# Performance work log

Measured on AMD Instinct MI355X. Metric: run time of the kernel, lower is better.

The kernel has to match this reference:

```python
"""Hybrid diffusion / flow-matching backbone: DEPTH layers over latent tokens with an un-noised context prefix.

Inputs:  x (BATCH, SEQ, D_MODEL) noisy latent tokens on a grid of width GRID_W (row = t // GRID_W, col = t % GRID_W)
         c (BATCH, D_MODEL) per-sample conditioning vector
         ctx (BATCH, CTX_LEN, D_MODEL) context tokens (no grid, no position)
         c_ctx (D_MODEL,) learned constant conditioning vector for context tokens
         plus per-layer weights (stacked over layers).
Output:  (BATCH, SEQ, D_MODEL) latent stream after DEPTH layers.

Even layers: one combined projection -> [windowed GQA with sink logits + 2-D axial rotary] || [bidirectional
multi-scale retention, chunkwise-recurrent], concatenated -> one output projection.
Odd layers: bidirectional Hyena order-2 gated long convolution (implicit filters, FFT).
Every layer: macaron half-step SwiGLU before and after the token mixer; sandwich RMSNorm with adaLN
shift/scale/gate on every sub-layer. Context and latent tokens share all layer weights.
"""
import math
import jax
import jax.numpy as jnp
from jax import lax
import numpy as np

D_MODEL = 1024
BATCH = 4
SEQ = 4096
DEPTH = 4

GRID_W = 64
CTX_LEN = 256
F32 = jnp.float32
EPS = 1e-6
NEG = -1e30
N_MOD = 9
FFN_RESIDUAL = 0.5
D_FF = 256 * math.ceil(8 * D_MODEL / 3 / 256)
HEAD_DIM = 64
A_Q_HEADS = D_MODEL // (2 * HEAD_DIM)
A_KV_HEADS = max(1, A_Q_HEADS // 4)
WINDOW = 128
BLOCK = 128
ROPE_BASE = 10000.0
R_DIM = 64
R_HEADS = D_MODEL // (2 * R_DIM)
R_CHUNK = 128
R_MIN_EXP = 5.0
A_Q_W = A_Q_HEADS * HEAD_DIM
A_KV_W = A_KV_HEADS * HEAD_DIM
R_W = R_HEADS * R_DIM
Q_WIDTHS = (A_Q_W, R_W, R_W)
KV_WIDTHS = (A_KV_W, A_KV_W, R_W, R_W)
Q_SIDE = sum(Q_WIDTHS)
IN_W = Q_SIDE + sum(KV_WIDTHS)
MIX_W = A_Q_W + R_W
HY_EMB = 33
HY_ORDER = 64
HY_SHORT = 3
HY_MAX_DECAY = math.log(1e-2) / 0.3
HY_MIN_DECAY = math.log(1e-2) / 1.5
N_EVEN = (DEPTH + 1) // 2
N_ODD = DEPTH // 2


def rmsnorm(x, g):
    xf = x.astype(F32)
    y = xf * lax.rsqrt(jnp.mean(xf * xf, -1, keepdims=True) + EPS)
    return (y * g.astype(F32)).astype(x.dtype)


def adaln_in(x, g, m, i):
    return rmsnorm(x, g) * (1.0 + m[:, :, 3 * i + 1]) + m[:, :, 3 * i]


def adaln_out(x, y, g, m, i, w):
    return x + w * m[:, :, 3 * i + 2] * rmsnorm(y, g)


def swiglu(h, w_gate, w_up, w_down):
    return (jax.nn.silu(h @ w_gate) * (h @ w_up)) @ w_down


def macaron_half(s, m, i, g_pre, g_post, w_gate, w_up, w_down):
    h = adaln_in(s, g_pre, m, i)
    return adaln_out(s, swiglu(h, w_gate, w_up, w_down), g_post, m, i, FFN_RESIDUAL)


def split_cols(z, widths):
    idx = np.cumsum(widths)[:-1].tolist()
    return jnp.split(z, idx, axis=-1)


def heads(a, d):
    return a.reshape(a.shape[0], a.shape[1], -1, d)


def axial_rope(L):
    n_rows = L // GRID_W
    row = jnp.repeat(jnp.arange(n_rows, dtype=F32), GRID_W)
    col = jnp.tile(jnp.arange(GRID_W, dtype=F32), n_rows)
    nf = HEAD_DIM // 4
    inv = ROPE_BASE ** (-jnp.arange(nf, dtype=F32) / nf)
    ang = jnp.concatenate([row[:, None] * inv, col[:, None] * inv], -1)
    return jnp.cos(ang), jnp.sin(ang)


def line_rope(L, d):
    inv = ROPE_BASE ** (-jnp.linspace(0.0, 1.0, d // 2, dtype=F32))
    ang = jnp.arange(L, dtype=F32)[:, None] * inv
    return jnp.cos(ang), jnp.sin(ang)


def apply_rope(x, cos, sin):
    half = x.shape[-1] // 2
    x1, x2 = x[..., :half], x[..., half:]
    c, s = cos[None, :, None], sin[None, :, None]
    return jnp.concatenate([x1 * c - x2 * s, x1 * s + x2 * c], -1).astype(x.dtype)


def window_attention(q, k, v, kc, vc, sink):
    '''Latent queries: one softmax over latent keys with |i-j| <= WINDOW, all context keys, and a sink.
    q: (B, L, Hq, dh); k, v: (B, L, Hkv, dh); kc, vc: (B, C, Hkv, dh); sink: (Hq,). Returns (B, L, Hq*dh).'''
    Bn, L, Hq, dh = q.shape
    G = k.shape[2]
    R = Hq // G
    nb = L // BLOCK
    T = BLOCK
    qb = q.reshape(Bn, nb, T, G, R, dh)
    pad = ((0, 0), (T, T), (0, 0), (0, 0))
    kp = jnp.pad(k, pad).reshape(Bn, nb + 2, T, G, dh)
    vp = jnp.pad(v, pad).reshape(Bn, nb + 2, T, G, dh)
    kb = jnp.concatenate([kp[:, :-2], kp[:, 1:-1], kp[:, 2:]], axis=2)
    vb = jnp.concatenate([vp[:, :-2], vp[:, 1:-1], vp[:, 2:]], axis=2)
    qi = jnp.arange(T)[:, None]
    kj = jnp.arange(3 * T)[None, :]
    kpos = jnp.arange(nb)[:, None, None] * T - T + kj
    valid = (jnp.abs(kj - T - qi) <= WINDOW)[None] & (kpos >= 0) & (kpos < L)
    scale = HEAD_DIM ** -0.5
    s_loc = jnp.einsum('bnqgrd,bnkgd->bngrqk', qb, kb).astype(F32) * scale
    s_loc = jnp.where(valid[None, :, None, None], s_loc, NEG)
    s_ctx = jnp.einsum('bnqgrd,bcgd->bngrqc', qb, kc).astype(F32) * scale
    s_sink = jnp.broadcast_to(sink.astype(F32).reshape(G, R)[None, None, :, :, None, None],
                              s_loc.shape[:-1] + (1,))
    p = jax.nn.softmax(jnp.concatenate([s_loc, s_ctx, s_sink], -1), axis=-1).astype(v.dtype)
    o = (jnp.einsum('bngrqk,bnkgd->bnqgrd', p[..., :3 * T], vb)
         + jnp.einsum('bngrqc,bcgd->bnqgrd', p[..., 3 * T:-1], vc))
    return o.reshape(Bn, L, Hq * dh)


def context_attention(qc, kc, vc, sink):
    '''Context queries: softmax over all context keys plus the sink. qc: (B, C, Hq, dh). Returns (B, C, Hq*dh).'''
    Bn, C, Hq, dh = qc.shape
    G = kc.shape[2]
    R = Hq // G
    qg = qc.reshape(Bn, C, G, R, dh)
    s = jnp.einsum('bqgrd,bkgd->bgrqk', qg, kc).astype(F32) * HEAD_DIM ** -0.5
    s_sink = jnp.broadcast_to(sink.astype(F32).reshape(G, R)[None, :, :, None, None], s.shape[:-1] + (1,))
    p = jax.nn.softmax(jnp.concatenate([s, s_sink], -1), axis=-1)[..., :-1].astype(vc.dtype)
    return jnp.einsum('bgrqk,bkgd->bqgrd', p, vc).reshape(Bn, C, Hq * dh)


def retention_chunks(q, k, v, log_g, s0):
    '''Chunkwise-recurrent retention along increasing index:
    o_n = sum_{m<=n} gamma^(n-m) (q_n . k_m) v_m + gamma^(n+1) q_n S0.
    q, k: (B, L, H, dk); v: (B, L, H, dv); log_g: (H,); s0: (B, H, dk, dv) float32.
    Returns o (B, L, H, dv) float32 and the final state (B, H, dk, dv).'''
    Bn, L, H, _ = q.shape
    dv = v.shape[-1]
    n = L // R_CHUNK
    T = R_CHUNK
    idx = jnp.arange(T, dtype=F32)
    diff = idx[:, None] - idx[None, :]
    d_in = jnp.where(diff[None] >= 0, jnp.exp(jnp.maximum(diff, 0.0)[None] * log_g[:, None, None]), 0.0)
    d_q = jnp.exp((idx + 1.0)[None, :] * log_g[:, None])
    d_k = jnp.exp((T - 1.0 - idx)[None, :] * log_g[:, None])
    d_c = jnp.exp(T * log_g)

    def to_chunks(a):
        return a.astype(F32).reshape(Bn, n, T, H, -1).transpose(1, 0, 3, 2, 4)

    def step(S, inp):
        qi, ki, vi = inp
        att = jnp.einsum('bhtd,bhsd->bhts', qi, ki) * d_in
        o = (jnp.einsum('bhts,bhse->bhte', att, vi)
             + jnp.einsum('bhtd,bhde->bhte', qi, S) * d_q[None, :, :, None])
        S = S * d_c[None, :, None, None] + jnp.einsum('bhsd,bhse->bhde', ki * d_k[None, :, :, None], vi)
        return S, o

    S, o = lax.scan(step, s0, (to_chunks(q), to_chunks(k), to_chunks(v)))
    return o.transpose(1, 0, 3, 2, 4).reshape(Bn, L, H, dv), S


def retention_final_state(k, v, log_g):
    L = k.shape[1]
    w = jnp.exp((L - 1.0 - jnp.arange(L, dtype=F32))[:, None] * log_g[None, :])
    return jnp.einsum('bthd,bthe,th->bhde', k.astype(F32), v.astype(F32), w)


def retention_out(o, g):
    o = o * lax.rsqrt(jnp.mean(o * o, -1, keepdims=True) + EPS)
    return o.reshape(o.shape[0], o.shape[1], -1).astype(g.dtype) * jax.nn.silu(g)


def even_mixer(h, hc, w_in, sink, decay_logit, w_out, rope_a, rope_r, ctx_full):
    '''Parallel head groups: windowed GQA (A) and bidirectional retention (B) from one combined
    projection, concatenated into one output projection. h: (B, L, D); hc: (B, C, D).
    Returns latent output and (if ctx_full) context output.'''
    lg_f = jax.nn.log_sigmoid(decay_logit[0].astype(F32))
    lg_b = jax.nn.log_sigmoid(decay_logit[1].astype(F32))
    z = h @ w_in
    aq, rq, rg = split_cols(z[..., :Q_SIDE], Q_WIDTHS)
    ak, av, rk, rv = split_cols(z[..., Q_SIDE:], KV_WIDTHS)
    aq = apply_rope(heads(aq, HEAD_DIM), *rope_a)
    ak = apply_rope(heads(ak, HEAD_DIM), *rope_a)
    av = heads(av, HEAD_DIM)
    rq = apply_rope(heads(rq, R_DIM), *rope_r)
    rk = apply_rope(heads(rk, R_DIM), *rope_r) * R_DIM ** -0.5
    rv = heads(rv, R_DIM)
    if ctx_full:
        zc = hc @ w_in
        aqc, rqc, rgc = split_cols(zc[..., :Q_SIDE], Q_WIDTHS)
        akc, avc, rkc, rvc = split_cols(zc[..., Q_SIDE:], KV_WIDTHS)
    else:
        akc, avc, rkc, rvc = split_cols(hc @ w_in[:, Q_SIDE:], KV_WIDTHS)
    akc, avc = heads(akc, HEAD_DIM), heads(avc, HEAD_DIM)
    rkc, rvc = heads(rkc, R_DIM) * R_DIM ** -0.5, heads(rvc, R_DIM)
    if ctx_full:
        aqc, rqc = heads(aqc, HEAD_DIM), heads(rqc, R_DIM)
        zero = jnp.zeros((hc.shape[0], R_HEADS, R_DIM, R_DIM), F32)
        oc_f, s_f = retention_chunks(rqc, rkc, rvc, lg_f, zero)
        oc_b, s_b = retention_chunks(rqc[:, ::-1], rkc[:, ::-1], rvc[:, ::-1], lg_b, zero)
        yc = jnp.concatenate([context_attention(aqc, akc, avc, sink),
                              retention_out(oc_f + oc_b[:, ::-1], rgc)], -1) @ w_out
    else:
        s_f = retention_final_state(rkc, rvc, lg_f)
        s_b = retention_final_state(rkc[:, ::-1], rvc[:, ::-1], lg_b)
        yc = None
    o_f, _ = retention_chunks(rq, rk, rv, lg_f, s_f)
    o_b, _ = retention_chunks(rq[:, ::-1], rk[:, ::-1], rv[:, ::-1], lg_b, s_b)
    a = window_attention(aq, ak, av, akc, avc, sink)
    y = jnp.concatenate([a, retention_out(o_f + o_b[:, ::-1], rg)], -1) @ w_out
    return y, yc


def hyena_filter(L, f0, fb0, f1, fb1, f2, fb2, f3, freq):
    '''Implicit filters for positions 0..L-1: sin-FFN over sinusoidal features times exponential decay.
    Returns forward (lags 0..L-1) and backward (lags 0..-(L-1)) filters, each (L, D_MODEL).'''
    t = jnp.linspace(0.0, 1.0, L, dtype=F32)[:, None]
    bands = (HY_EMB - 1) // 2
    w = 2.0 * math.pi * jnp.arange(L, dtype=F32)[:, None] / L
    f = jnp.linspace(1e-4, bands - 1, bands, dtype=F32)[None]
    z = jnp.concatenate([t, jnp.cos(f * w), -jnp.sin(f * w)], -1)
    fr = freq.astype(F32)
    a = jnp.sin(fr * (z @ f0.astype(F32) + fb0.astype(F32)))
    a = jnp.sin(fr * (a @ f1.astype(F32) + fb1.astype(F32)))
    a = jnp.sin(fr * (a @ f2.astype(F32) + fb2.astype(F32)))
    k = (a @ f3.astype(F32)).reshape(L, 2, D_MODEL)
    deltas = jnp.abs(jnp.linspace(HY_MIN_DECAY, HY_MAX_DECAY, D_MODEL, dtype=F32))
    k = k * jnp.exp(-t * deltas)[:, None, :]
    return k[:, 0], k[:, 1]


def bidir_fftconv(u, k_f, k_b, bias):
    '''Two-sided long convolution y_n = sum_m u_m k(n - m) + u_n * bias, with k(l) = k_f[l] for l >= 0 and
    k_b[-l] for l < 0, via FFT with zero padding to 2L. u: (B, L, D).'''
    L = u.shape[1]
    k = jnp.concatenate([k_f, jnp.zeros_like(k_f[:1]), k_b[:0:-1]], 0)
    uf = jnp.fft.rfft(u.astype(F32), n=2 * L, axis=1)
    kf = jnp.fft.rfft(k, n=2 * L, axis=0)
    y = jnp.fft.irfft(uf * kf[None], n=2 * L, axis=1)[:, :L]
    return (y + u.astype(F32) * bias.astype(F32)).astype(u.dtype)


def short_conv(z, w, b):
    L = z.shape[1]
    half = HY_SHORT // 2
    zp = jnp.pad(z, ((0, 0), (half, half), (0, 0)))
    return sum(zp[:, i:i + L] * w[i] for i in range(HY_SHORT)) + b


def hyena_mixer(h, w_in, b_in, w_sh, b_sh, f0, fb0, f1, fb1, f2, fb2, f3, freq, bias, w_out):
    '''Hyena order 2 over one sequence h (B, L, D): y = x0 * (k * (x1 * v)), filters generated for L.'''
    L = h.shape[1]
    z = short_conv(h @ w_in + b_in, w_sh, b_sh)
    x0, x1, v = jnp.split(z, 3, axis=-1)
    k_f, k_b = hyena_filter(L, f0, fb0, f1, fb1, f2, fb2, f3, freq)
    y = x0 * bidir_fftconv(v * x1, k_f, k_b, bias)
    return y @ w_out


def setup_inputs(seed: int = 0) -> dict:
    key = jax.random.key(seed)
    ks = iter(jax.random.split(key, 32))
    D = D_MODEL

    def nrm(shape, s):
        return jax.random.normal(next(ks), shape, F32) * s

    expo = jnp.arange(R_HEADS, dtype=F32) + R_MIN_EXP
    decay0 = jnp.log(2.0 ** expo - 1.0)
    return {
        'x': nrm((BATCH, SEQ, D), 1.0),
        'c': nrm((BATCH, D), 1.0),
        'ctx': nrm((BATCH, CTX_LEN, D), 1.0),
        'c_ctx': nrm((D,), 1.0),
        'w_mod': nrm((DEPTH, D, N_MOD * D), 0.5 * D ** -0.5),
        'b_mod': nrm((DEPTH, N_MOD * D), 0.02),
        'norm_pre': 1.0 + nrm((DEPTH, 3, D), 0.02),
        'norm_post': 1.0 + nrm((DEPTH, 3, D), 0.02),
        'ffn_gate': nrm((DEPTH, 2, D, D_FF), D ** -0.5),
        'ffn_up': nrm((DEPTH, 2, D, D_FF), D ** -0.5),
        'ffn_down': nrm((DEPTH, 2, D_FF, D), D_FF ** -0.5),
        'mix_w_in': nrm((N_EVEN, D, IN_W), D ** -0.5),
        'attn_sink': nrm((N_EVEN, A_Q_HEADS), 0.5),
        'ret_decay': decay0 + nrm((N_EVEN, 2, R_HEADS), 0.1),
        'mix_w_out': nrm((N_EVEN, MIX_W, D), MIX_W ** -0.5),
        'hy_w_in': nrm((N_ODD, D, 3 * D), D ** -0.5),
        'hy_b_in': nrm((N_ODD, 3 * D), 0.02),
        'hy_short_w': nrm((N_ODD, HY_SHORT, 3 * D), HY_SHORT ** -0.5),
        'hy_short_b': nrm((N_ODD, 3 * D), 0.02),
        'hy_f0': nrm((N_ODD, HY_EMB, HY_ORDER), HY_EMB ** -0.5),
        'hy_fb0': nrm((N_ODD, HY_ORDER), 0.1),
        'hy_f1': nrm((N_ODD, HY_ORDER, HY_ORDER), HY_ORDER ** -0.5),
        'hy_fb1': nrm((N_ODD, HY_ORDER), 0.1),
        'hy_f2': nrm((N_ODD, HY_ORDER, HY_ORDER), HY_ORDER ** -0.5),
        'hy_fb2': nrm((N_ODD, HY_ORDER), 0.1),
        'hy_f3': nrm((N_ODD, HY_ORDER, 2 * D), 0.05 * HY_ORDER ** -0.5),
        'hy_freq': 1.0 + nrm((N_ODD, HY_ORDER), 0.02),
        'hy_bias': nrm((N_ODD, D), 1.0),
        'hy_w_out': nrm((N_ODD, D, D), D ** -0.5),
    }


def reference(x, c, ctx, c_ctx, w_mod, b_mod, norm_pre, norm_post, ffn_gate, ffn_up, ffn_down,
              mix_w_in, attn_sink, ret_decay, mix_w_out, hy_w_in, hy_b_in, hy_short_w, hy_short_b,
              hy_f0, hy_fb0, hy_f1, hy_fb1, hy_f2, hy_fb2, hy_f3, hy_freq, hy_bias, hy_w_out):
    Bn, L, D = x.shape
    rope_a = axial_rope(L)
    rope_r = line_rope(L, R_DIM)
    sc = jax.nn.silu(c)
    scc = jax.nn.silu(c_ctx)[None]
    last_reader = DEPTH - 1 if (DEPTH - 1) % 2 == 0 else DEPTH - 2
    for l in range(DEPTH):
        ctx_live = l <= last_reader
        ctx_full = l < last_reader
        m = (sc @ w_mod[l] + b_mod[l]).reshape(Bn, 1, N_MOD, D)
        mc = (scc @ w_mod[l] + b_mod[l]).reshape(1, 1, N_MOD, D)
        x = macaron_half(x, m, 0, norm_pre[l, 0], norm_post[l, 0], ffn_gate[l, 0], ffn_up[l, 0], ffn_down[l, 0])
        if ctx_live:
            ctx = macaron_half(ctx, mc, 0, norm_pre[l, 0], norm_post[l, 0],
                               ffn_gate[l, 0], ffn_up[l, 0], ffn_down[l, 0])
        h = adaln_in(x, norm_pre[l, 1], m, 1)
        hc = adaln_in(ctx, norm_pre[l, 1], mc, 1) if ctx_live else None
        if l % 2 == 0:
            e = l // 2
            y, yc = even_mixer(h, hc, mix_w_in[e], attn_sink[e], ret_decay[e], mix_w_out[e],
                               rope_a, rope_r, ctx_full)
        else:
            o = l // 2
            hp = (hy_w_in[o], hy_b_in[o], hy_short_w[o], hy_short_b[o], hy_f0[o], hy_fb0[o], hy_f1[o],
                  hy_fb1[o], hy_f2[o], hy_fb2[o], hy_f3[o], hy_freq[o], hy_bias[o], hy_w_out[o])
            y = hyena_mixer(h, *hp)
            yc = hyena_mixer(hc, *hp) if ctx_full else None
        x = adaln_out(x, y, norm_post[l, 1], m, 1, 1.0)
        x = macaron_half(x, m, 2, norm_pre[l, 2], norm_post[l, 2], ffn_gate[l, 1], ffn_up[l, 1], ffn_down[l, 1])
        if ctx_full:
            ctx = adaln_out(ctx, yc, norm_post[l, 1], mc, 1, 1.0)
            ctx = macaron_half(ctx, mc, 2, norm_pre[l, 2], norm_post[l, 2],
                               ffn_gate[l, 1], ffn_up[l, 1], ffn_down[l, 1])
    return x
```

## Files before the change

### kernel.hip

```cpp
#include <hip/hip_runtime.h>
#include <hip/hip_cooperative_groups.h>
#include <cstdio>
namespace cg = cooperative_groups;

#define LAS __attribute__((address_space(3)))
typedef unsigned short bf16_t;
typedef short bf16x8 __attribute__((ext_vector_type(8)));
typedef float f32x4 __attribute__((ext_vector_type(4)));
typedef unsigned u32x4 __attribute__((ext_vector_type(4)));

constexpr int D = 1024, NB = 4, SEQ = 4096, CL = 256, TL = NB * SEQ, TC = NB * CL, T = TL + TC, DFF = 2816, INW = 2816, HYW = 3072;
constexpr int NMOD = 9;
constexpr float EPS = 1e-6f;
constexpr int NCH = 34;
constexpr int LDS_BYTES = 144 * 1024;

constexpr size_t SZ_WGU = (size_t)2 * DFF * D * 2, SZ_WD = (size_t)D * DFF * 2, SZ_WIN = (size_t)INW * D * 2, SZ_WOUT = (size_t)D * D * 2, SZ_HWIN = (size_t)HYW * D * 2;
constexpr size_t WS_WGU = 0;
constexpr size_t WS_WD = WS_WGU + 8 * SZ_WGU;
constexpr size_t WS_WIN = WS_WD + 8 * SZ_WD;
constexpr size_t WS_WOUT = WS_WIN + 2 * SZ_WIN;
constexpr size_t WS_HWIN = WS_WOUT + 2 * SZ_WOUT;
constexpr size_t WS_HWOUT = WS_HWIN + 2 * SZ_HWIN;
constexpr size_t WS_MOD = WS_HWOUT + 2 * SZ_WOUT;
constexpr size_t WS_ROPE = WS_MOD + (size_t)4 * 5 * NMOD * D * 4;
constexpr size_t WS_XC = WS_ROPE + (size_t)4 * SEQ * 32 * 4;
constexpr size_t WS_H = WS_XC + (size_t)TC * D * 4;
constexpr size_t WS_BIG = WS_H + (size_t)T * D * 2;
constexpr size_t WS_Y = WS_BIG + (size_t)T * HYW * 2;
constexpr size_t WS_MIX = WS_Y + (size_t)T * D * 4;
constexpr size_t SZ_ST = (size_t)NB * NCH * 8 * 4096 * 4;
constexpr size_t WS_ST = WS_MIX + (size_t)T * D * 2;
constexpr size_t SZ_KF = (size_t)(SEQ + CL) * 2 * D * 4;
constexpr size_t WS_KF = WS_ST + 4 * SZ_ST;
constexpr size_t WS_YP = WS_KF + 2 * SZ_KF;
constexpr size_t WS_BAR = WS_YP + (size_t)4 * TC * D * 4;
constexpr size_t WS_END = WS_BAR + 16384;

struct KP { const float* in[29]; float* out; unsigned char* ws; };
extern __shared__ __attribute__((aligned(16))) unsigned char g_smem[];
constexpr int PTAB_OFF = LDS_BYTES - 512;
__device__ __forceinline__ const float* pin_ld(int k) {
    const unsigned long long v = *(volatile LAS unsigned long long*)((LAS unsigned char*)g_smem + PTAB_OFF + 8 * k);
    const unsigned lo = __builtin_amdgcn_readfirstlane((unsigned)v), hi = __builtin_amdgcn_readfirstlane((unsigned)(v >> 32));
    return (const float*)(((unsigned long long)hi << 32) | lo);
}
struct KQ { float* out; unsigned char* ws; };

__device__ __forceinline__ bf16_t f2bf(float f) { unsigned u = __float_as_uint(f); u += 0x7FFFu + ((u >> 16) & 1u); return (bf16_t)(u >> 16); }
__device__ __forceinline__ float bf2f(bf16_t b) { return __uint_as_float(((unsigned)b) << 16); }
__device__ __forceinline__ float silu_f(float x) { return x / (1.0f + __expf(-x)); }
__device__ __forceinline__ int ltid() { int t = threadIdx.x; asm volatile("" : "+v"(t)); return t; }
__device__ __forceinline__ float wave_sum(float v) {
#pragma unroll
    for (int o = 32; o > 0; o >>= 1) v += __shfl_xor(v, o, 64);
    return v;
}


#define XB_TMO      128
#define XB_XCNT(j)  (256  + 64 * (j))
#define XB_XSUB(j)  (1280 + 64 * (j))
#define XB_XGEN(j)  (2304 + 64 * (j))
#define XB_TOP      3328
#define XB_TOPGEN   3392
#define XCD_BAR_WORDS 3456
#define XB_SPIN_CAP (1u << 18)
__device__ __forceinline__ unsigned xb_ld(unsigned* p)              { return __hip_atomic_load(p, __ATOMIC_RELAXED, __HIP_MEMORY_SCOPE_AGENT); }
__device__ __forceinline__ unsigned xb_add(unsigned* p, unsigned v) { return __hip_atomic_fetch_add(p, v, __ATOMIC_RELAXED, __HIP_MEMORY_SCOPE_AGENT); }
__device__ __forceinline__ unsigned xb_xcc_id() { return (unsigned)__builtin_amdgcn_s_getreg((3 << 11) | 20) & 0xFu; }
#define XB_SPIN(cond, bar) do { unsigned _sp = 0; while (cond) { __builtin_amdgcn_s_sleep(1); \
    if ((++_sp & 255u) == 0u) { if (xb_ld(&(bar)[XB_TMO])) break; if (_sp > XB_SPIN_CAP) { atomicAdd(&(bar)[XB_TMO], 1u); break; } } } } while (0)
struct XcdBarrier { unsigned* bar; unsigned x; volatile LAS unsigned* st; };
__device__ __forceinline__ XcdBarrier xcd_barrier_post(unsigned* bar, volatile LAS unsigned* st) {
    XcdBarrier b; b.bar = bar; b.x = xb_xcc_id(); b.st = st;
    if (threadIdx.x == 0) (void)xb_add(&bar[XB_XCNT(b.x)], 1u);
    return b;
}
__device__ __forceinline__ void xcd_barrier_complete(unsigned* bar, unsigned x, unsigned& nloc, unsigned& nx) {
    const unsigned G = gridDim.x * gridDim.y * gridDim.z;
    unsigned sum, cnt, mine, sp = 0u;
    for (;;) {
        sum = 0u; cnt = 0u; mine = 0u;
#pragma unroll
        for (unsigned j = 0; j < 16; ++j) { const unsigned c = xb_ld(&bar[XB_XCNT(j)]); sum += c; cnt += (c > 0u) ? 1u : 0u; mine = (j == x) ? c : mine; }
        if (sum == G) break;
        __builtin_amdgcn_s_sleep(1);
        if ((++sp & 255u) == 0u) { if (xb_ld(&bar[XB_TMO])) break; if (sp > XB_SPIN_CAP) { atomicAdd(&bar[XB_TMO], 1u); break; } }
    }
    nloc = mine > 0u ? mine : 1u; nx = cnt > 0u ? cnt : 1u;
}
__device__ __forceinline__ void xcd_barrier_impl(unsigned* bar, volatile LAS unsigned* st) {
    asm volatile("s_waitcnt vmcnt(0)" ::: "memory");
    __syncthreads();
    if (ltid() == 0) {
        const unsigned x = xb_xcc_id();
        __builtin_amdgcn_s_waitcnt(0);
        unsigned nloc = st[0], nx = st[1];
        if (nloc == 0u) { xcd_barrier_complete(bar, x, nloc, nx); st[0] = nloc; st[1] = nx; }
        const unsigned old = xb_add(&bar[XB_XSUB(x)], 1u);
        const unsigned gen = old / nloc;
        if (old + 1u == (gen + 1u) * nloc) {
            __builtin_amdgcn_fence(__ATOMIC_RELEASE, "agent");
            asm volatile("s_waitcnt vmcnt(0)" ::: "memory");
            const unsigned og = xb_add(&bar[XB_TOP], 1u);
            const unsigned tg = og / nx;
            if (og + 1u == (tg + 1u) * nx) xb_add(&bar[XB_TOPGEN], 1u);
            else XB_SPIN(xb_ld(&bar[XB_TOPGEN]) == tg, bar);
            __builtin_amdgcn_fence(__ATOMIC_ACQUIRE, "agent");
            xb_add(&bar[XB_XGEN(x)], 1u);
            asm volatile("s_waitcnt vmcnt(0)" ::: "memory");
        } else {
            XB_SPIN(xb_ld(&bar[XB_XGEN(x)]) == gen, bar);
            __builtin_amdgcn_fence(__ATOMIC_ACQUIRE, "agent");
            asm volatile("s_waitcnt vmcnt(0)" ::: "memory");
        }
    }
    __syncthreads();
}
#define GRID_BAR() xcd_barrier_impl((unsigned*)(p.ws + WS_BAR), (volatile LAS unsigned*)((LAS unsigned char*)smem + LDS_BYTES - 16))

namespace pg8 {
constexpr int BM = 256, BK = 64, HALF = 128, HTB = HALF * BK * 2, STAGE_BYTES = 8 * HTB, NXCD = 8, WGM = 8;
__host__ __device__ __forceinline__ int lds_byte(int r, int c) { const int st = (r >> 4) * 2 + (c >> 5), rr = r & 15, cc = c & 31, ob = rr * 64 + cc * 2; return st * 1024 + (ob ^ (((ob >> 9) & 1) << 5)); }
__host__ __device__ __forceinline__ void stage_rc(int b, int& R, int& C) { const int st = b / 1024, sb = b % 1024, swz = sb ^ (((sb >> 9) & 1) << 5); R = (st >> 1) * 16 + swz / 64; C = (st & 1) * 32 + (swz % 64) / 2; }
__host__ __device__ __forceinline__ int perm32(int rho) { const int n = rho >> 4, i = rho & 15; return 8 * (i >> 2) + 4 * n + (i & 3); }
struct Unit { int pm, pn; };
struct Gemm { const bf16_t* A; const bf16_t* Bt; int M, N, K, ld; };
struct StaticOrder {
    int nM, nN, nwg, G, c;
    __device__ void init(int M, int N, int G_, int c_) { nM = M / BM; nN = N / BM; nwg = nM * nN; G = G_; c = c_; }
    __device__ bool next(int i, Unit& u) const {
        const long Lx = (long)i * G + c; if (Lx >= nwg) return false;
        int wgid = (int)Lx; { const int q = nwg / NXCD, r = nwg % NXCD, xcd = wgid % NXCD, off = wgid / NXCD; wgid = (xcd < r ? xcd * (q + 1) : r * (q + 1) + (xcd - r) * q) + off; }
        const int nig = WGM * nN, gid = wgid / nig, fm = gid * WGM, gsz = (nM - fm) < WGM ? (nM - fm) : WGM;
        u.pm = fm + ((wgid % nig) % gsz); u.pn = (wgid % nig) / gsz; return true;
    }
};
__device__ __forceinline__ unsigned cvt_pk_bf16(float lo, float hi) { unsigned r; asm volatile("v_cvt_pk_bf16_f32 %0, %1, %2" : "=v"(r) : "v"(lo), "v"(hi)); return r; }

struct EpiF32 {
    static constexpr bool PERM = false;
    float* C; int ldc;
    __device__ __forceinline__ void operator()(const f32x4 (&acc)[2][2][4][2], const Unit& u, int wr, int wc, int fr, int fq) const {
        const int row0 = u.pm * BM + wr * 64 + fr, col0 = u.pn * BM + wc * 32 + 4 * fq;
#pragma unroll
        for (int ai = 0; ai < 2; ++ai)
#pragma unroll
            for (int m = 0; m < 4; ++m) { float* rowp = C + (size_t)(row0 + ai * HALF + m * 16) * ldc + col0;
#pragma unroll
                for (int bj = 0; bj < 2; ++bj)
#pragma unroll
                    for (int n = 0; n < 2; ++n) *(f32x4*)(rowp + bj * HALF + n * 16) = acc[ai][bj][m][n]; }
    }
};
struct EpiBf16 {
    static constexpr bool PERM = true;
    bf16_t* O; int ldc; const float* bias;
    __device__ __forceinline__ void operator()(const f32x4 (&acc)[2][2][4][2], const Unit& u, int wr, int wc, int fr, int fq) const {
        const int row0 = u.pm * BM + wr * 64 + fr; const int col0 = u.pn * BM + wc * 32 + 8 * fq;
        f32x4 bv[2][2];
#pragma unroll
        for (int bj = 0; bj < 2; ++bj)
#pragma unroll
            for (int n = 0; n < 2; ++n) bv[bj][n] = bias ? *(const f32x4*)(bias + col0 + bj * HALF + 4 * n) : (f32x4){0.f, 0.f, 0.f, 0.f};
#pragma unroll
        for (int ai = 0; ai < 2; ++ai)
#pragma unroll
            for (int m = 0; m < 4; ++m) { bf16_t* rowp = O + (size_t)(row0 + ai * HALF + m * 16) * ldc + col0;
#pragma unroll
                for (int bj = 0; bj < 2; ++bj) { f32x4 v0 = acc[ai][bj][m][0] + bv[bj][0], v1 = acc[ai][bj][m][1] + bv[bj][1];
                    u32x4 w; w.x = cvt_pk_bf16(v0[0], v0[1]); w.y = cvt_pk_bf16(v0[2], v0[3]); w.z = cvt_pk_bf16(v1[0], v1[1]); w.w = cvt_pk_bf16(v1[2], v1[3]);
                    *(u32x4*)(rowp + bj * HALF) = w; } }
    }
};
struct EpiSwiGLU {
    static constexpr bool PERM = true;
    bf16_t* O; int ldc;
    __device__ __forceinline__ void operator()(const f32x4 (&acc)[2][2][4][2], const Unit& u, int wr, int wc, int fr, int fq) const {
        const int row0 = u.pm * BM + wr * 64 + fr; const int col0 = u.pn * HALF + wc * 32 + 8 * fq;
#pragma unroll
        for (int ai = 0; ai < 2; ++ai)
#pragma unroll
            for (int m = 0; m < 4; ++m) { bf16_t* rowp = O + (size_t)(row0 + ai * HALF + m * 16) * ldc + col0;
                float v[8];
#pragma unroll
                for (int n = 0; n < 2; ++n)
#pragma unroll
                    for (int j = 0; j < 4; ++j) { const float g = acc[ai][0][m][n][j], up = acc[ai][1][m][n][j]; v[n * 4 + j] = silu_f(g) * up; }
                u32x4 w; w.x = cvt_pk_bf16(v[0], v[1]); w.y = cvt_pk_bf16(v[2], v[3]); w.z = cvt_pk_bf16(v[4], v[5]); w.w = cvt_pk_bf16(v[6], v[7]);
                *(u32x4*)rowp = w; }
    }
};

template <class Epi, class Sched>
__device__ __forceinline__ void gemm_phase(LAS unsigned char* lds, const Gemm g, const Sched& S, const Epi& E) {
    const int tid = ltid(), wid = __builtin_amdgcn_readfirstlane(tid >> 6), lane = tid & 63, wr = wid >> 2, wc = wid & 3, fr = lane & 15, fq = lane >> 4;
    const int K = g.ld, nt = g.K / BK;
    unsigned voffA[2], voffB[2];
#pragma unroll
    for (int i = 0; i < 2; ++i) { int R, C; stage_rc(tid * 16 + i * 8192, R, C); const int Rb = Epi::PERM ? ((R & ~31) + perm32(R & 31)) : R;
        voffA[i] = (unsigned)(R * K + C) * 2u; voffB[i] = (unsigned)(Rb * K + C) * 2u; }
    const size_t kstep = (size_t)(BK * 2);
    const size_t hstep = (size_t)HALF * K * 2;
    const size_t tstep = 2 * hstep;
    const unsigned ldsw = (unsigned)wid * 1024u;
    const int aoff = lds_byte(wr * 64 + fr, fq * 8), boff = lds_byte(wc * 32 + fr, fq * 8);
#define PG8_SA(b, h) (((b) * 2 + (h)) * HTB)
#define PG8_SB(b, h) ((4 + (b) * 2 + (h)) * HTB)
#define PG8_STAGE(bufoff, gbase, voff) do { _Pragma("unroll") for (int _i = 0; _i < 2; ++_i) \
        __builtin_amdgcn_global_load_lds((const unsigned*)((const char*)(gbase) + (voff)[_i]), (LAS unsigned*)(lds + (bufoff) + ldsw + _i * 8192), 16, 0, 0); } while (0)
#define PG8_LDA(dst, b, h) do { _Pragma("unroll") for (int m = 0; m < 4; ++m) _Pragma("unroll") for (int k = 0; k < 2; ++k) dst[m][k] = *(const LAS bf16x8*)(lds + PG8_SA(b, h) + aoff + m * 2048 + k * 1024); } while (0)
#define PG8_LDB(dst, b, h) do { _Pragma("unroll") for (int n = 0; n < 2; ++n) _Pragma("unroll") for (int k = 0; k < 2; ++k) dst[n][k] = *(const LAS bf16x8*)(lds + PG8_SB(b, h) + boff + n * 2048 + k * 1024); } while (0)
#define PG8_MMA(ai, bj, At, Bt) do { __builtin_amdgcn_s_setprio(1); _Pragma("unroll") for (int m = 0; m < 4; ++m) _Pragma("unroll") for (int n = 0; n < 2; ++n) _Pragma("unroll") for (int k = 0; k < 2; ++k) \
        acc[ai][bj][m][n] = __builtin_amdgcn_mfma_f32_16x16x32_bf16(Bt[n][k], At[m][k], acc[ai][bj][m][n], 0, 0, 0); __builtin_amdgcn_s_setprio(0); } while (0)
#define PG8_WAIT_V(n) asm volatile("s_waitcnt vmcnt(" #n ")" ::: "memory")
#define PG8_WAIT_L(n) asm volatile("s_waitcnt lgkmcnt(" #n ")" ::: "memory")
#define PG8_BAR __builtin_amdgcn_s_barrier()
#define PG8_SCHED __builtin_amdgcn_sched_barrier(0)
    Unit cur, nxt; int ui = 0;
    if (!S.next(0, cur)) return;
    f32x4 acc[2][2][4][2];
#pragma unroll
    for (int a = 0; a < 2; ++a)
#pragma unroll
        for (int b = 0; b < 2; ++b)
#pragma unroll
            for (int m = 0; m < 4; ++m)
#pragma unroll
                for (int n = 0; n < 2; ++n) acc[a][b][m][n] = (f32x4){0.f, 0.f, 0.f, 0.f};
    bf16x8 At[4][2], B0[2][2], B1[2][2];
    const char* cA = (const char*)g.A + (size_t)cur.pm * tstep; const char* cB = (const char*)g.Bt + (size_t)cur.pn * tstep;
    PG8_STAGE(PG8_SB(0, 0), cB, voffB); PG8_STAGE(PG8_SA(0, 0), cA, voffA); PG8_STAGE(PG8_SB(0, 1), cB + hstep, voffB); PG8_STAGE(PG8_SA(0, 1), cA + hstep, voffA);
    if (wr == 1) PG8_BAR;
    PG8_WAIT_V(4); PG8_BAR;
    PG8_STAGE(PG8_SB(1, 0), cB + kstep, voffB); PG8_STAGE(PG8_SA(1, 0), cA + kstep, voffA); PG8_STAGE(PG8_SB(1, 1), cB + hstep + kstep, voffB);
    PG8_WAIT_V(6); PG8_BAR;
    for (;;) {
        const bool has_next = S.next(ui + 1, nxt);
        const char* nA = has_next ? (const char*)g.A + (size_t)nxt.pm * tstep : cA; const char* nB = has_next ? (const char*)g.Bt + (size_t)nxt.pn * tstep : cB;
        for (int t = 0; t < nt; t += 2) {
            const bool last = (t == nt - 2);
            const char* a1 = cA + (size_t)(t + 1) * kstep;
            const char* a2 = last ? nA : cA + (size_t)(t + 2) * kstep; const char* b2 = last ? nB : cB + (size_t)(t + 2) * kstep;
            const char* a3 = a2 + kstep; const char* b3 = b2 + kstep;
            PG8_LDB(B0, 0, 0); PG8_SCHED; PG8_LDA(At, 0, 0); PG8_STAGE(PG8_SA(1, 1), a1 + hstep, voffA);
            PG8_WAIT_L(8); PG8_BAR; PG8_WAIT_L(0); PG8_MMA(0, 0, At, B0); PG8_BAR; PG8_SCHED;
            PG8_LDB(B1, 0, 1); PG8_STAGE(PG8_SB(0, 0), b2, voffB);
            PG8_BAR; PG8_WAIT_L(0); PG8_MMA(0, 1, At, B1); PG8_BAR;
            PG8_LDA(At, 0, 1); PG8_STAGE(PG8_SA(0, 0), a2, voffA);
            PG8_BAR; PG8_WAIT_L(0); PG8_MMA(1, 0, At, B0); PG8_BAR; PG8_SCHED;
            PG8_STAGE(PG8_SB(0, 1), b2 + hstep, voffB);
            PG8_WAIT_V(6); PG8_BAR; PG8_MMA(1, 1, At, B1); PG8_BAR;
            PG8_LDB(B0, 1, 0); PG8_SCHED; PG8_LDA(At, 1, 0); PG8_STAGE(PG8_SA(0, 1), a2 + hstep, voffA);
            PG8_WAIT_L(8); PG8_BAR; PG8_WAIT_L(0); PG8_MMA(0, 0, At, B0); PG8_BAR; PG8_SCHED;
            PG8_LDB(B1, 1, 1); PG8_STAGE(PG8_SB(1, 0), b3, voffB);
            PG8_BAR; PG8_WAIT_L(0); PG8_MMA(0, 1, At, B1); PG8_BAR;
            PG8_LDA(At, 1, 1); PG8_STAGE(PG8_SA(1, 0), a3, voffA);
            PG8_BAR; PG8_WAIT_L(0); PG8_MMA(1, 0, At, B0); PG8_BAR; PG8_SCHED;
            PG8_STAGE(PG8_SB(1, 1), b3 + hstep, voffB);
            PG8_WAIT_V(6); PG8_BAR; PG8_MMA(1, 1, At, B1); PG8_BAR;
        }
        E(acc, cur, wr, wc, fr, fq);
        if (!has_next) break;
#pragma unroll
        for (int a = 0; a < 2; ++a)
#pragma unroll
            for (int b = 0; b < 2; ++b)
#pragma unroll
                for (int m = 0; m < 4; ++m)
#pragma unroll
                    for (int n = 0; n < 2; ++n) acc[a][b][m][n] = (f32x4){0.f, 0.f, 0.f, 0.f};
        cur = nxt; cA = nA; cB = nB; ++ui;
    }
    PG8_WAIT_V(0);
    if (wr == 0) PG8_BAR;
    PG8_BAR;
#undef PG8_SA
#undef PG8_SB
#undef PG8_STAGE
#undef PG8_LDA
#undef PG8_LDB
#undef PG8_MMA
#undef PG8_WAIT_V
#undef PG8_WAIT_L
#undef PG8_BAR
#undef PG8_SCHED
}
}

template <class Epi>
__device__ __forceinline__ void run_gemm(unsigned char* smem, const bf16_t* A, const bf16_t* Bt, int M, int N, int K, const Epi& E) {
    pg8::Gemm g{A, Bt, M, N, K, K}; pg8::StaticOrder S; S.init(M, N, (int)gridDim.x, (int)blockIdx.x);
    pg8::gemm_phase<Epi, pg8::StaticOrder>((LAS unsigned char*)smem, g, S, E);
}
__device__ __forceinline__ void run_gemm_f32_split(unsigned char* smem, const bf16_t* A, const bf16_t* Bt, int M, int K, float* Yo, float* YP) {
    for (int part = 0; part < 2; ++part) {
        pg8::Gemm g; pg8::StaticOrder S; pg8::EpiF32 E;
        if (part == 0) { g = pg8::Gemm{A, Bt, TL, D, K, K}; S.init(TL, D, (int)gridDim.x, (int)blockIdx.x); E = pg8::EpiF32{Yo, D}; }
        else {
            if (M <= TL || blockIdx.x >= 64) break;
            const int ks = blockIdx.x >> 4;
            int koff, klen;
            if (K == DFF) { koff = (ks < 2) ? ks * 768 : 1536 + (ks - 2) * 640; klen = (ks < 2) ? 768 : 640; }
            else { klen = K / 4; koff = ks * klen; }
            g = pg8::Gemm{A + (size_t)TL * K + koff, Bt + koff, TC, D, klen, K}; S.init(TC, D, 16, (int)(blockIdx.x & 15)); E = pg8::EpiF32{YP + (size_t)ks * TC * D, D};
        }
        pg8::gemm_phase<pg8::EpiF32, pg8::StaticOrder>((LAS unsigned char*)smem, g, S, E);
        __syncthreads();
    }
}

__device__ __forceinline__ float* xrow(const KQ p, int t) { return t < TL ? p.out + (size_t)t * D : (float*)(p.ws + WS_XC) + (size_t)(t - TL) * D; }
__device__ __forceinline__ int modrow(int t) { return t < TL ? (t >> 12) : 4; }
__device__ __forceinline__ const float* modp(const KQ p, int l, int mr, int idx) { return (const float*)(p.ws + WS_MOD) + ((size_t)(l * 5 + mr) * NMOD + idx) * D; }

__device__ __forceinline__ void p0_setup(const KQ p, float* sm) {
    const int tid = ltid(), bid = blockIdx.x, nb = gridDim.x;
    const int gtid = bid * 512 + tid, gthreads = nb * 512;
    {
        const float4* xs = (const float4*)pin_ld(0); float4* xd = (float4*)p.out;
        for (int i = gtid; i < TL * D / 4; i += gthreads) xd[i] = xs[i];
        const float4* cs = (const float4*)pin_ld(2); float4* cd = (float4*)(p.ws + WS_XC);
        for (int i = gtid; i < TC * D / 4; i += gthreads) cd[i] = cs[i];
    }
    {
        float* rope = (float*)(p.ws + WS_ROPE);
        for (int idx = gtid; idx < SEQ * 32; idx += gthreads) {
            const int t = idx >> 5, i = idx & 31;
            const int ii = i & 15; const float pos = (i < 16) ? (float)(t >> 6) : (float)(t & 63);
            const float invA = powf(10000.0f, -(float)ii / 16.0f);
            const float angA = pos * invA;
            rope[idx] = cosf(angA); rope[SEQ * 32 + idx] = sinf(angA);
            const float ex = (float)i * (1.0f / 31.0f);
            const float invR = powf(10000.0f, -ex);
            const float angR = (float)t * invR;
            rope[2 * SEQ * 32 + idx] = cosf(angR); rope[3 * SEQ * 32 + idx] = sinf(angR);
        }
    }
    {
        float* tile = sm;
        for (int g = bid; g < 20864; g += nb) {
            int j, tl;
            if (g < 16896) { j = g / 704; tl = g % 704; }
            else if (g < 18304) { j = 24 + (g - 16896) / 704; tl = (g - 16896) % 704; }
            else if (g < 18816) { j = 26 + (g - 18304) / 256; tl = (g - 18304) % 256; }
            else if (g < 20352) { j = 28 + (g - 18816) / 768; tl = (g - 18816) % 768; }
            else { j = 30 + (g - 20352) / 256; tl = (g - 20352) % 256; }
            const float* src; bf16_t* dst; int K, N, mode = 0;
            if (j < 8) { src = pin_ld(8) + (size_t)j * D * DFF; dst = (bf16_t*)(p.ws + WS_WGU + (size_t)j * SZ_WGU); K = D; N = DFF; mode = 1; }
            else if (j < 16) { src = pin_ld(9) + (size_t)(j - 8) * D * DFF; dst = (bf16_t*)(p.ws + WS_WGU + (size_t)(j - 8) * SZ_WGU); K = D; N = DFF; mode = 2; }
            else if (j < 24) { src = pin_ld(10) + (size_t)(j - 16) * DFF * D; dst = (bf16_t*)(p.ws + WS_WD + (size_t)(j - 16) * SZ_WD); K = DFF; N = D; }
            else if (j < 26) { src = pin_ld(11) + (size_t)(j - 24) * D * INW; dst = (bf16_t*)(p.ws + WS_WIN + (size_t)(j - 24) * SZ_WIN); K = D; N = INW; mode = 3; }
            else if (j < 28) { src = pin_ld(14) + (size_t)(j - 26) * D * D; dst = (bf16_t*)(p.ws + WS_WOUT + (size_t)(j - 26) * SZ_WOUT); K = D; N = D; }
            else if (j < 30) { src = pin_ld(15) + (size_t)(j - 28) * D * HYW; dst = (bf16_t*)(p.ws + WS_HWIN + (size_t)(j - 28) * SZ_HWIN); K = D; N = HYW; }
            else { src = pin_ld(28) + (size_t)(j - 30) * D * D; dst = (bf16_t*)(p.ws + WS_HWOUT + (size_t)(j - 30) * SZ_WOUT); K = D; N = D; }
            const int ntn = N / 64; const int k0 = (tl / ntn) * 64, n0 = (tl % ntn) * 64;
            __syncthreads();
#pragma unroll
            for (int i = 0; i < 2; ++i) { const int k = i * 32 + (tid >> 4), n4 = (tid & 15) * 4; const float4 v = *(const float4*)(src + (size_t)(k0 + k) * N + n0 + n4);
                tile[k * 65 + n4] = v.x; tile[k * 65 + n4 + 1] = v.y; tile[k * 65 + n4 + 2] = v.z; tile[k * 65 + n4 + 3] = v.w; }
            __syncthreads();
            {
                const int n = tid >> 3, k8 = (tid & 7) * 8; const int gn = n0 + n;
                float sc_ = 1.0f; int row = gn;
                if (mode == 1) row = 256 * (gn >> 7) + (gn & 127);
                else if (mode == 2) row = 256 * (gn >> 7) + 128 + (gn & 127);
                else if (mode == 3) { if (gn < 512 || (gn >= 1792 && gn < 2304)) sc_ = 0.125f; }
                float v[8];
#pragma unroll
                for (int j = 0; j < 8; ++j) v[j] = tile[(k8 + j) * 65 + n] * sc_;
                u32x4 o4; o4.x = pg8::cvt_pk_bf16(v[0], v[1]); o4.y = pg8::cvt_pk_bf16(v[2], v[3]); o4.z = pg8::cvt_pk_bf16(v[4], v[5]); o4.w = pg8::cvt_pk_bf16(v[6], v[7]);
                *(u32x4*)(dst + (size_t)row * K + k0 + k8) = o4;
            }
        }
        __syncthreads();
    }
    {
        float* sc = sm;
        float* red = sm + 5 * 1024;
        for (int i = tid; i < 5 * 1024; i += 512) { const int r = i >> 10, k = i & 1023; const float v = (r < 4) ? pin_ld(1)[r * D + k] : pin_ld(3)[k]; sc[i] = silu_f(v); }
        __syncthreads();
        const int w = tid >> 6, lane = tid & 63;
        for (int it = bid; it < 288; it += nb) {
            const int l = it / 72, c0 = (it % 72) * 128;
            const float* wm = pin_ld(4) + (size_t)l * D * (NMOD * D) + c0 + 2 * lane;
            float a[5][2];
#pragma unroll
            for (int r = 0; r < 5; ++r) { a[r][0] = 0.f; a[r][1] = 0.f; }
            for (int k = w * 128; k < w * 128 + 128; ++k) {
                const float2 wv = *(const float2*)(wm + (size_t)k * (NMOD * D));
#pragma unroll
                for (int r = 0; r < 5; ++r) { const float s = sc[r * 1024 + k]; a[r][0] += s * wv.x; a[r][1] += s * wv.y; }
            }
#pragma unroll
            for (int r = 0; r < 5; ++r) { red[(w * 5 + r) * 128 + 2 * lane] = a[r][0]; red[(w * 5 + r) * 128 + 2 * lane + 1] = a[r][1]; }
            __syncthreads();
            for (int i = tid; i < 5 * 128; i += 512) {
                const int r = i >> 7, c = i & 127; float s = 0.f;
#pragma unroll
                for (int ww = 0; ww < 8; ++ww) s += red[(ww * 5 + r) * 128 + c];
                s += pin_ld(5)[(size_t)l * (NMOD * D) + c0 + c];
                ((float*)(p.ws + WS_MOD))[(size_t)(l * 5 + r) * (NMOD * D) + c0 + c] = s;
            }
            __syncthreads();
        }
    }
    {
        float* z = sm;
        float* a1 = sm + 16 * 36;
        float* a2 = a1 + 16 * 64;
        float* a3 = a2 + 16 * 64;
        float* tl = a3 + 16 * 64;
        const float HMAX = -4.605170185988091f / 0.3f, HMIN = -4.605170185988091f / 1.5f;
        for (int it = bid; it < 544; it += nb) {
            const int o = it / 272, r = it % 272;
            const int Lf = (r < 256) ? SEQ : CL; const int p0 = (r < 256) ? r * 16 : (r - 256) * 16;
            float* kf = (float*)(p.ws + WS_KF + (size_t)o * SZ_KF) + ((r < 256) ? (size_t)0 : (size_t)2 * SEQ * D);
            const float* f0 = pin_ld(19) + (size_t)o * 33 * 64; const float* fb0 = pin_ld(20) + o * 64;
            const float* f1 = pin_ld(21) + (size_t)o * 64 * 64; const float* fb1 = pin_ld(22) + o * 64;
            const float* f2 = pin_ld(23) + (size_t)o * 64 * 64; const float* fb2 = pin_ld(24) + o * 64;
            const float* f3 = pin_ld(25) + (size_t)o * 64 * 2048; const float* fq = pin_ld(26) + o * 64;
            __syncthreads();
            for (int idx = tid; idx < 16 * 33; idx += 512) {
                const int ps = idx / 33, f = idx % 33; const int i = p0 + ps;
                const float tlin = (float)i * (1.0f / (float)(Lf - 1));
                const float w = (6.283185307179586f * (float)i) / (float)Lf;
                float v;
                if (f == 0) { v = tlin; tl[ps] = tlin; }
                else { const int jj = (f - 1) & 15; const float fj = 1e-4f + (float)jj * ((15.0f - 1e-4f) / 15.0f); v = (f <= 16) ? cosf(fj * w) : -sinf(fj * w); }
                z[ps * 36 + f] = v;
            }
            __syncthreads();
            for (int idx = tid; idx < 16 * 64; idx += 512) { const int ps = idx >> 6, oc = idx & 63; float s = fb0[oc];
                for (int f = 0; f < 33; ++f) s += z[ps * 36 + f] * f0[f * 64 + oc];
                a1[idx] = sinf(fq[oc] * s); }
            __syncthreads();
            for (int idx = tid; idx < 16 * 64; idx += 512) { const int ps = idx >> 6, oc = idx & 63; float s = fb1[oc];
                for (int f = 0; f < 64; ++f) s += a1[ps * 64 + f] * f1[f * 64 + oc];
                a2[idx] = sinf(fq[oc] * s); }
            __syncthreads();
            for (int idx = tid; idx < 16 * 64; idx += 512) { const int ps = idx >> 6, oc = idx & 63; float s = fb2[oc];
                for (int f = 0; f < 64; ++f) s += a2[ps * 64 + f] * f2[f * 64 + oc];
                a3[idx] = sinf(fq[oc] * s); }
            __syncthreads();
            for (int q = 0; q < 4; ++q) {
                const int c = tid + 512 * q; const int dir = c >> 10, d = c & 1023;
                float acc[16];
#pragma unroll
                for (int ps = 0; ps < 16; ++ps) acc[ps] = 0.f;
                for (int f = 0; f < 64; ++f) { const float wv = f3[f * 2048 + c];
#pragma unroll
                    for (int ps = 0; ps < 16; ++ps) acc[ps] += a3[ps * 64 + f] * wv; }
                const float delta = fabsf(HMIN + (float)d * ((HMAX - HMIN) / 1023.0f));
#pragma unroll
                for (int ps = 0; ps < 16; ++ps) {
                    const float kvv = acc[ps] * expf(-tl[ps] * delta);
                    if (r < 256) {
                        bf16_t* rk = (bf16_t*)(p.ws + WS_KF + (size_t)o * SZ_KF) + (size_t)d * 8192;
                        const int m = p0 + ps;
                        if (dir == 0) rk[4095 - m] = f2bf(kvv); else if (m > 0) rk[4095 + m] = f2bf(kvv);
                        if (dir == 0 && m == 0) rk[8191] = 0;
                    } else kf[((size_t)dir * Lf + p0 + ps) * D + d] = kvv;
                }
            }
        }
        __syncthreads();
    }
}

__device__ __forceinline__ void rowphase(const KQ p, int Mupd, const float* Y, int lu, int gidx, float wgt, const float* gpost,
                         int Mnext, int ln, const float* gpre, int shidx, int scidx, bf16_t* Hout) {
    const int tid = ltid(), w = tid >> 6, lane = tid & 63;
    const int Mmax = Mupd > Mnext ? Mupd : Mnext;
    for (int t = (blockIdx.x * 8 + w) * 2; t < Mmax; t += gridDim.x * 16) {
        float* xr = xrow(p, t); const int mr = modrow(t);
        float4 xv[2][4];
#pragma unroll
        for (int rr = 0; rr < 2; ++rr)
#pragma unroll
            for (int q = 0; q < 4; ++q) xv[rr][q] = *(const float4*)(xr + rr * D + q * 256 + lane * 4);
        if (Y != nullptr && t < Mupd) {
            float4 yv[2][4]; float ss[2] = {0.f, 0.f};
#pragma unroll
            for (int rr = 0; rr < 2; ++rr)
#pragma unroll
                for (int q = 0; q < 4; ++q) {
                    if (t < TL) yv[rr][q] = *(const float4*)(Y + (size_t)(t + rr) * D + q * 256 + lane * 4);
                    else { const float* yp = (const float*)(p.ws + WS_YP) + (size_t)(t + rr - TL) * D + q * 256 + lane * 4;
                        const float4 a0 = *(const float4*)yp, a1 = *(const float4*)(yp + (size_t)TC * D), a2 = *(const float4*)(yp + (size_t)2 * TC * D), a3 = *(const float4*)(yp + (size_t)3 * TC * D);
                        yv[rr][q] = make_float4(a0.x + a1.x + a2.x + a3.x, a0.y + a1.y + a2.y + a3.y, a0.z + a1.z + a2.z + a3.z, a0.w + a1.w + a2.w + a3.w); }
                    ss[rr] += yv[rr][q].x * yv[rr][q].x + yv[rr][q].y * yv[rr][q].y + yv[rr][q].z * yv[rr][q].z + yv[rr][q].w * yv[rr][q].w; }
            ss[0] = wave_sum(ss[0]); ss[1] = wave_sum(ss[1]);
            const float r0 = rsqrtf(ss[0] * (1.0f / D) + EPS) * wgt, r1 = rsqrtf(ss[1] * (1.0f / D) + EPS) * wgt;
            const float* gm = modp(p, lu, mr, gidx);
#pragma unroll
            for (int q = 0; q < 4; ++q) {
                const float4 g4 = *(const float4*)(gm + q * 256 + lane * 4); const float4 p4 = *(const float4*)(gpost + q * 256 + lane * 4);
                const float cx = g4.x * p4.x, cy = g4.y * p4.y, cz = g4.z * p4.z, cw = g4.w * p4.w;
                xv[0][q].x += r0 * cx * yv[0][q].x; xv[0][q].y += r0 * cy * yv[0][q].y; xv[0][q].z += r0 * cz * yv[0][q].z; xv[0][q].w += r0 * cw * yv[0][q].w;
                xv[1][q].x += r1 * cx * yv[1][q].x; xv[1][q].y += r1 * cy * yv[1][q].y; xv[1][q].z += r1 * cz * yv[1][q].z; xv[1][q].w += r1 * cw * yv[1][q].w;
                *(float4*)(xr + q * 256 + lane * 4) = xv[0][q]; *(float4*)(xr + D + q * 256 + lane * 4) = xv[1][q];
            }
        }
        if (Hout != nullptr && t < Mnext) {
            float ss[2] = {0.f, 0.f};
#pragma unroll
            for (int rr = 0; rr < 2; ++rr)
#pragma unroll
                for (int q = 0; q < 4; ++q) ss[rr] += xv[rr][q].x * xv[rr][q].x + xv[rr][q].y * xv[rr][q].y + xv[rr][q].z * xv[rr][q].z + xv[rr][q].w * xv[rr][q].w;
            ss[0] = wave_sum(ss[0]); ss[1] = wave_sum(ss[1]);
            const float rn[2] = {rsqrtf(ss[0] * (1.0f / D) + EPS), rsqrtf(ss[1] * (1.0f / D) + EPS)};
            const float* sh = modp(p, ln, mr, shidx); const float* sc = modp(p, ln, mr, scidx);
#pragma unroll
            for (int q = 0; q < 4; ++q) {
                const float4 g4 = *(const float4*)(gpre + q * 256 + lane * 4); const float4 s4 = *(const float4*)(sc + q * 256 + lane * 4); const float4 h4 = *(const float4*)(sh + q * 256 + lane * 4);
                const float mx_ = g4.x * (1.0f + s4.x), my_ = g4.y * (1.0f + s4.y), mz_ = g4.z * (1.0f + s4.z), mw_ = g4.w * (1.0f + s4.w);
#pragma unroll
                for (int rr = 0; rr < 2; ++rr) {
                    const float h0 = xv[rr][q].x * rn[rr] * mx_ + h4.x, h1 = xv[rr][q].y * rn[rr] * my_ + h4.y;
                    const float h2 = xv[rr][q].z * rn[rr] * mz_ + h4.z, h3 = xv[rr][q].w * rn[rr] * mw_ + h4.w;
                    uint2 pk; pk.x = pg8::cvt_pk_bf16(h0, h1); pk.y = pg8::cvt_pk_bf16(h2, h3);
                    *(uint2*)(Hout + (size_t)(t + rr) * D + q * 256 + lane * 4) = pk;
                }
            }
        }
    }
}

__device__ __forceinline__ float log_sigmoid(float x) { return -log1pf(expf(-x)); }
__device__ __forceinline__ int chunk_t0(int b, int cidx) { return cidx < 32 ? b * SEQ + cidx * 128 : TL + b * CL + (cidx - 32) * 128; }

__device__ __forceinline__ void m1_rope_states(const KQ p, int e, float* sm) {
    const int tid = ltid(), bid = blockIdx.x, nb = gridDim.x;
    bf16_t* Z = (bf16_t*)(p.ws + WS_BIG);
    const float* rope = (const float*)(p.ws + WS_ROPE);
    for (int idx = bid * 512 + tid; idx < TL * 576; idx += nb * 512) {
        const int t = idx / 576, r = idx % 576; const int hd = r >> 5, i = r & 31;
        const int cb = hd < 16 ? hd * 64 : 1536 + (hd - 16) * 64;
        const int tb = (hd >= 8 && hd < 16) ? 2 : 0; const int pos = t & (SEQ - 1);
        const float c = rope[(size_t)tb * SEQ * 32 + pos * 32 + i], s = rope[(size_t)(tb + 1) * SEQ * 32 + pos * 32 + i];
        bf16_t* zp = Z + (size_t)t * INW + cb + i;
        const float x1 = bf2f(zp[0]), x2 = bf2f(zp[32]);
        zp[0] = f2bf(x1 * c - x2 * s); zp[32] = f2bf(x1 * s + x2 * c);
    }
    float* Ks = sm;
    float* Vs = sm + 128 * 64;
    float* wf = Vs + 128 * 64;
    float* wb = wf + 128;
    float* AF = (float*)(p.ws + WS_ST); float* AB = AF + SZ_ST / 4;
    const float* dec = pin_ld(13) + e * 16;
    for (int it = bid; it < NB * NCH * 8; it += nb) {
        const int h = it & 7, cidx = (it >> 3) % NCH, b = it / (8 * NCH);
        const int t0 = chunk_t0(b, cidx); const bool lat = cidx < 32;
        const float lgf = log_sigmoid(dec[h]), lgb = log_sigmoid(dec[8 + h]);
        __syncthreads();
        if (tid < 128) { wf[tid] = expf(lgf * (float)(127 - tid)); wb[tid] = expf(lgb * (float)tid); }
        const int kc = 1792 + h * 64, vc = 2304 + h * 64;
#pragma unroll
        for (int q = 0; q < 8; ++q) {
            const int idx = tid + 512 * q; const int r = idx >> 5, i = idx & 31;
            bf16_t* zp = Z + (size_t)(t0 + r) * INW + kc + i;
            float x1 = bf2f(zp[0]), x2 = bf2f(zp[32]);
            if (lat) {
                const int pos = (t0 + r) & (SEQ - 1);
                const float c = rope[(size_t)2 * SEQ * 32 + pos * 32 + i], s = rope[(size_t)3 * SEQ * 32 + pos * 32 + i];
                const bf16_t o1 = f2bf(x1 * c - x2 * s), o2 = f2bf(x1 * s + x2 * c);
                zp[0] = o1; zp[32] = o2; x1 = bf2f(o1); x2 = bf2f(o2);
            }
            Ks[r * 64 + i] = x1; Ks[r * 64 + 32 + i] = x2;
        }
#pragma unroll
        for (int q = 0; q < 16; ++q) { const int idx = tid + 512 * q; const int r = idx >> 6, c = idx & 63; Vs[idx] = bf2f(Z[(size_t)(t0 + r) * INW + vc + c]); }
        __syncthreads();
        const int d = tid >> 3, e0 = (tid & 7) * 8;
        float af[8], ab[8];
#pragma unroll
        for (int j = 0; j < 8; ++j) { af[j] = 0.f; ab[j] = 0.f; }
        for (int s = 0; s < 128; ++s) {
            const float kv = Ks[s * 64 + d]; const float kfw = kv * wf[s], kbw = kv * wb[s];
            const float4 v0 = *(const float4*)(Vs + s * 64 + e0), v1 = *(const float4*)(Vs + s * 64 + e0 + 4);
            af[0] += kfw * v0.x; af[1] += kfw * v0.y; af[2] += kfw * v0.z; af[3] += kfw * v0.w; af[4] += kfw * v1.x; af[5] += kfw * v1.y; af[6] += kfw * v1.z; af[7] += kfw * v1.w;
            ab[0] += kbw * v0.x; ab[1] += kbw * v0.y; ab[2] += kbw * v0.z; ab[3] += kbw * v0.w; ab[4] += kbw * v1.x; ab[5] += kbw * v1.y; ab[6] += kbw * v1.z; ab[7] += kbw * v1.w;
        }
        const size_t so = ((size_t)(b * NCH + cidx) * 8 + h) * 4096 + d * 64 + e0;
        *(float4*)(AF + so) = make_float4(af[0], af[1], af[2], af[3]); *(float4*)(AF + so + 4) = make_float4(af[4], af[5], af[6], af[7]);
        *(float4*)(AB + so) = make_float4(ab[0], ab[1], ab[2], ab[3]); *(float4*)(AB + so + 4) = make_float4(ab[4], ab[5], ab[6], ab[7]);
    }
    __syncthreads();
}

__device__ __forceinline__ void m2_scan(const KQ p, int e) {
    float* AF = (float*)(p.ws + WS_ST); float* AB = AF + SZ_ST / 4; float* TF = AB + SZ_ST / 4; float* TB = TF + SZ_ST / 4;
    const float* dec = pin_ld(13) + e * 16;
    for (int idx = blockIdx.x * 512 + ltid(); idx < NB * 8 * 4096; idx += gridDim.x * 512) {
        const int el = idx & 4095, h = (idx >> 12) & 7, b = idx >> 15;
        const float gf = expf(log_sigmoid(dec[h]) * 128.0f), gb = expf(log_sigmoid(dec[8 + h]) * 128.0f);
#define SIDX(c) (((size_t)(b * NCH + (c)) * 8 + h) * 4096 + el)
        const float afc0 = AF[SIDX(32)], afc1 = AF[SIDX(33)], abc0 = AB[SIDX(32)], abc1 = AB[SIDX(33)];
        TF[SIDX(32)] = 0.f; TF[SIDX(33)] = afc0; TB[SIDX(33)] = 0.f; TB[SIDX(32)] = abc1;
        float sf = gf * afc0 + afc1, sb = abc0 + gb * abc1;
        for (int c = 0; c < 32; ++c) { TF[SIDX(c)] = sf; sf = gf * sf + AF[SIDX(c)]; }
        for (int c = 31; c >= 0; --c) { TB[SIDX(c)] = sb; sb = AB[SIDX(c)] + gb * sb; }
#undef SIDX
    }
}

typedef short bf16x4 __attribute__((ext_vector_type(4)));
__device__ __forceinline__ bf16x8 pack8(const f32x4& a, const f32x4& b) {
    u32x4 w; w.x = pg8::cvt_pk_bf16(a[0], a[1]); w.y = pg8::cvt_pk_bf16(a[2], a[3]); w.z = pg8::cvt_pk_bf16(b[0], b[1]); w.w = pg8::cvt_pk_bf16(b[2], b[3]);
    return __builtin_bit_cast(bf16x8, w);
}
__device__ __forceinline__ void m3_outputs(const KQ p, int e, bool ctx_full, unsigned char* smem) {
    const int tid = ltid(), bid = blockIdx.x, nb = gridDim.x;
    const int w = tid >> 6, lane = tid & 63, ln = lane & 15, g4 = lane >> 4;
    const bf16_t* Z = (const bf16_t*)(p.ws + WS_BIG);
    bf16_t* MIX = (bf16_t*)(p.ws + WS_MIX);
    const float* dec = pin_ld(13) + e * 16;
    const float* sink = pin_ld(12) + e * 8;
    const float* TF = (const float*)(p.ws + WS_ST) + 2 * (SZ_ST / 4); const float* TB = TF + SZ_ST / 4;
    const int nchunk = ctx_full ? NCH : 32;
    const int nitems = NB * nchunk * 8;
    bf16_t* Kt = (bf16_t*)smem;
    bf16_t* Vt = Kt + 128 * 72;
    bf16_t* TfT = Vt + 64 * 136;
    bf16_t* TbT = TfT + 64 * 72;
    const int i = 16 * w + ln;
    for (int it = bid; it < 2 * nitems; it += nb) {
        const bool is_attn = it >= nitems; const int ii = is_attn ? it - nitems : it;
        const int h = ii & 7, cidx = (ii >> 3) % nchunk, b = ii / (8 * nchunk);
        const int t0 = chunk_t0(b, cidx); const bool lat = cidx < 32;
        f32x4 O[4];
#pragma unroll
        for (int m = 0; m < 4; ++m) O[m] = (f32x4){0.f, 0.f, 0.f, 0.f};
        if (!is_attn) {
            const float lgf = log_sigmoid(dec[h]), lgb = log_sigmoid(dec[8 + h]);
            __syncthreads();
#pragma unroll
            for (int q = 0; q < 2; ++q) { const int idx = tid + 512 * q; const int r = idx >> 3, pc = idx & 7; const bf16_t* zr = Z + (size_t)(t0 + r) * INW + h * 64 + pc * 8;
                *(u32x4*)(Kt + r * 72 + pc * 8) = *(const u32x4*)(zr + 1792);
                const bf16x8 vv = *(const bf16x8*)(zr + 2304);
#pragma unroll
                for (int j = 0; j < 8; ++j) Vt[(pc * 8 + j) * 136 + r] = (bf16_t)vv[j]; }
            const size_t so = ((size_t)(b * NCH + cidx) * 8 + h) * 4096;
#pragma unroll
            for (int q = 0; q < 8; ++q) { const int idx = tid + 512 * q; const int d = idx >> 6, ee = idx & 63; TfT[ee * 72 + d] = f2bf(TF[so + idx]); TbT[ee * 72 + d] = f2bf(TB[so + idx]); }
            __builtin_amdgcn_sched_barrier(0);
            bf16x8 qf[2], qff[2], qfb[2];
            { const bf16_t* qr = Z + (size_t)(t0 + i) * INW + 512 + h * 64 + 8 * g4;
              const float cf = __expf(lgf * (float)(i + 1)), cb = __expf(lgb * (float)(128 - i));
#pragma unroll
              for (int k2 = 0; k2 < 2; ++k2) { qf[k2] = *(const bf16x8*)(qr + 32 * k2);
                  f32x4 a0, a1, b0, b1;
#pragma unroll
                  for (int j = 0; j < 4; ++j) { const float x0 = bf2f((bf16_t)qf[k2][j]), x1 = bf2f((bf16_t)qf[k2][4 + j]); a0[j] = x0 * cf; a1[j] = x1 * cf; b0[j] = x0 * cb; b1[j] = x1 * cb; }
                  qff[k2] = pack8(a0, a1); qfb[k2] = pack8(b0, b1); } }
            __builtin_amdgcn_sched_barrier(0);
            __syncthreads();
#pragma unroll
            for (int m = 0; m < 4; ++m)
#pragma unroll
                for (int k2 = 0; k2 < 2; ++k2) {
                    const bf16x8 af = *(const bf16x8*)(TfT + (16 * m + ln) * 72 + 32 * k2 + 8 * g4);
                    const bf16x8 ab = *(const bf16x8*)(TbT + (16 * m + ln) * 72 + 32 * k2 + 8 * g4);
                    O[m] = __builtin_amdgcn_mfma_f32_16x16x32_bf16(af, qff[k2], O[m], 0, 0, 0);
                    O[m] = __builtin_amdgcn_mfma_f32_16x16x32_bf16(ab, qfb[k2], O[m], 0, 0, 0);
                    __builtin_amdgcn_sched_barrier(0);
                }
            const float lf2 = lgf * 1.44269504f, lb2 = lgb * 1.44269504f; const int di = i - 4 * g4;
            const float bfw = lf2 * (float)di, bbw = -lb2 * (float)di;
            f32x4 st[8];
#pragma unroll
            for (int mt = 0; mt < 8; ++mt) {
                f32x4 a = (f32x4){0.f, 0.f, 0.f, 0.f};
#pragma unroll
                for (int k2 = 0; k2 < 2; ++k2) { const bf16x8 kf = *(const bf16x8*)(Kt + (16 * mt + ln) * 72 + 32 * k2 + 8 * g4); a = __builtin_amdgcn_mfma_f32_16x16x32_bf16(kf, qf[k2], a, 0, 0, 0); }
#pragma unroll
                for (int rg = 0; rg < 4; ++rg) { const int cc = 16 * mt + rg; const int df = di - cc;
                    const float arg = (df > 0) ? fmaf(-lf2, (float)cc, bfw) : fmaf(lb2, (float)cc, bbw);
                    float wgt = __builtin_amdgcn_exp2f(arg); wgt = (df == 0) ? 2.0f : wgt;
                    a[rg] *= wgt; }
                st[mt] = a;
                __builtin_amdgcn_sched_barrier(0);
            }
#pragma unroll
            for (int ks = 0; ks < 4; ++ks) {
                const bf16x8 pfr = pack8(st[2 * ks], st[2 * ks + 1]);
#pragma unroll
                for (int m = 0; m < 4; ++m) {
                    const bf16_t* vr = Vt + (16 * m + ln) * 136 + 32 * ks + 4 * g4;
                    const bf16x4 v0 = *(const bf16x4*)vr, v1 = *(const bf16x4*)(vr + 16);
                    const bf16x8 vf = __builtin_shufflevector(v0, v1, 0, 1, 2, 3, 4, 5, 6, 7);
                    O[m] = __builtin_amdgcn_mfma_f32_16x16x32_bf16(vf, pfr, O[m], 0, 0, 0);
                }
                __builtin_amdgcn_sched_barrier(0);
            }
            float ss = 0.f;
#pragma unroll
            for (int m = 0; m < 4; ++m)
#pragma unroll
                for (int rg = 0; rg < 4; ++rg) ss += O[m][rg] * O[m][rg];
            ss += __shfl_xor(ss, 16, 64); ss += __shfl_xor(ss, 32, 64);
            const float rn = rsqrtf(ss * (1.0f / 64.0f) + EPS);
#pragma unroll
            for (int m = 0; m < 4; ++m) {
                const int ee = 16 * m + 4 * g4;
                const bf16x4 gv = *(const bf16x4*)(Z + (size_t)(t0 + i) * INW + 1024 + h * 64 + ee);
                uint2 o2; o2.x = pg8::cvt_pk_bf16(O[m][0] * rn * silu_f(bf2f((bf16_t)gv[0])), O[m][1] * rn * silu_f(bf2f((bf16_t)gv[1])));
                o2.y = pg8::cvt_pk_bf16(O[m][2] * rn * silu_f(bf2f((bf16_t)gv[2])), O[m][3] * rn * silu_f(bf2f((bf16_t)gv[3])));
                *(uint2*)(MIX + (size_t)(t0 + i) * D + 512 + h * 64 + ee) = o2;
            }
        } else {
            const int gk = h >> 2;
            bf16x8 qf[2];
            { const bf16_t* qr = Z + (size_t)(t0 + i) * INW + h * 64 + 8 * g4; qf[0] = *(const bf16x8*)qr; qf[1] = *(const bf16x8*)(qr + 32); }
            float mx = sink[h], l = (g4 == 0) ? 1.0f : 0.0f;
            const int qpos = lat ? (cidx * 128 + i) : 0;
            for (int tl = 0; tl < 5; ++tl) {
                int kt0; int kp0 = 0; const bool isc = tl >= 3;
                if (!isc) { if (!lat) continue; const int kc = cidx - 1 + tl; if (kc < 0 || kc >= 32) continue; kt0 = b * SEQ + kc * 128; kp0 = kc * 128; }
                else kt0 = TL + b * CL + (tl - 3) * 128;
                __syncthreads();
#pragma unroll
                for (int q = 0; q < 2; ++q) { const int idx = tid + 512 * q; const int r = idx >> 3, pc = idx & 7; const bf16_t* zr = Z + (size_t)(kt0 + r) * INW + gk * 64 + pc * 8;
                    *(u32x4*)(Kt + r * 72 + pc * 8) = *(const u32x4*)(zr + 1536);
                    const bf16x8 vv = *(const bf16x8*)(zr + 1664);
#pragma unroll
                    for (int j = 0; j < 8; ++j) Vt[(pc * 8 + j) * 136 + r] = (bf16_t)vv[j]; }
                __syncthreads();
                f32x4 st[8];
                float mloc = -1e30f;
#pragma unroll
                for (int mt = 0; mt < 8; ++mt) {
                    f32x4 a = (f32x4){0.f, 0.f, 0.f, 0.f};
#pragma unroll
                    for (int k2 = 0; k2 < 2; ++k2) { const bf16x8 kf = *(const bf16x8*)(Kt + (16 * mt + ln) * 72 + 32 * k2 + 8 * g4); a = __builtin_amdgcn_mfma_f32_16x16x32_bf16(kf, qf[k2], a, 0, 0, 0); }
                    if (!isc) {
#pragma unroll
                        for (int rg = 0; rg < 4; ++rg) { const int dd = qpos - (kp0 + 16 * mt + 4 * g4 + rg); if (dd > 128 || dd < -128) a[rg] = -1e30f; }
                    }
#pragma unroll
                    for (int rg = 0; rg < 4; ++rg) mloc = fmaxf(mloc, a[rg]);
                    st[mt] = a;
                    __builtin_amdgcn_sched_barrier(0);
                }
                mloc = fmaxf(mloc, __shfl_xor(mloc, 16, 64)); mloc = fmaxf(mloc, __shfl_xor(mloc, 32, 64));
                const float mnew = fmaxf(mx, mloc);
                const float sc = __expf(mx - mnew); mx = mnew; l *= sc;
#pragma unroll
                for (int m = 0; m < 4; ++m) O[m] *= sc;
#pragma unroll
                for (int mt = 0; mt < 8; ++mt)
#pragma unroll
                    for (int rg = 0; rg < 4; ++rg) { const float pv = __expf(st[mt][rg] - mnew); st[mt][rg] = pv; l += pv; }
#pragma unroll
                for (int ks = 0; ks < 4; ++ks) {
                    const bf16x8 pfr = pack8(st[2 * ks], st[2 * ks + 1]);
#pragma unroll
                    for (int m = 0; m < 4; ++m) {
                        const bf16_t* vr = Vt + (16 * m + ln) * 136 + 32 * ks + 4 * g4;
                        const bf16x4 v0 = *(const bf16x4*)vr, v1 = *(const bf16x4*)(vr + 16);
                        const bf16x8 vf = __builtin_shufflevector(v0, v1, 0, 1, 2, 3, 4, 5, 6, 7);
                        O[m] = __builtin_amdgcn_mfma_f32_16x16x32_bf16(vf, pfr, O[m], 0, 0, 0);
                    }
                    __builtin_amdgcn_sched_barrier(0);
                }
            }
            l += __shfl_xor(l, 16, 64); l += __shfl_xor(l, 32, 64);
            const float inv = 1.0f / l;
#pragma unroll
            for (int m = 0; m < 4; ++m) {
                uint2 o2; o2.x = pg8::cvt_pk_bf16(O[m][0] * inv, O[m][1] * inv); o2.y = pg8::cvt_pk_bf16(O[m][2] * inv, O[m][3] * inv);
                *(uint2*)(MIX + (size_t)(t0 + i) * D + h * 64 + 16 * m + 4 * g4) = o2;
            }
        }
    }
    __syncthreads();
}

__device__ __forceinline__ void h2_shortconv(const KQ p, int o, int M, unsigned char* smem) {
    const int tid = ltid();
    const bf16_t* ZH = (const bf16_t*)(p.ws + WS_BIG);
    const float* w = pin_ld(17) + (size_t)o * 3 * HYW; const float* bs = pin_ld(18) + (size_t)o * HYW;
    bf16_t* VXT = (bf16_t*)(p.ws + WS_Y); bf16_t* X0T = VXT + (size_t)D * TL;
    bf16_t* tx = (bf16_t*)smem;
    bf16_t* tv = tx + 64 * 72;
    const int tok = tid >> 3, cg8 = (tid & 7) * 8;
    for (int it = blockIdx.x; it < (TL / 64) * 16; it += gridDim.x) {
        const int c0 = (it & 15) * 64, t0 = (it >> 4) * 64;
        const int t = t0 + tok; const int pos = t & (SEQ - 1); const bool first = pos == 0, last = pos == SEQ - 1;
        float zz[3][8];
#pragma unroll
        for (int k = 0; k < 3; ++k) {
            const int c = k * 1024 + c0 + cg8;
            const bf16x8 zc = *(const bf16x8*)(ZH + (size_t)t * HYW + c);
            bf16x8 zp = zc, zn = zc;
            if (!first) zp = *(const bf16x8*)(ZH + (size_t)(t - 1) * HYW + c);
            if (!last) zn = *(const bf16x8*)(ZH + (size_t)(t + 1) * HYW + c);
#pragma unroll
            for (int j = 0; j < 8; ++j) {
                float sacc = bs[c + j] + bf2f((bf16_t)zc[j]) * w[HYW + c + j];
                if (!first) sacc += bf2f((bf16_t)zp[j]) * w[c + j];
                if (!last) sacc += bf2f((bf16_t)zn[j]) * w[2 * HYW + c + j];
                zz[k][j] = sacc;
            }
        }
        __syncthreads();
#pragma unroll
        for (int j = 0; j < 8; ++j) { tx[(cg8 + j) * 72 + tok] = f2bf(zz[0][j]); tv[(cg8 + j) * 72 + tok] = f2bf(zz[2][j] * zz[1][j]); }
        __syncthreads();
        { const int ch = tid >> 3, tk = (tid & 7) * 8;
          *(u32x4*)(X0T + (size_t)(c0 + ch) * TL + t0 + tk) = *(const u32x4*)(tx + ch * 72 + tk);
          *(u32x4*)(VXT + (size_t)(c0 + ch) * TL + t0 + tk) = *(const u32x4*)(tv + ch * 72 + tk); }
    }
    __syncthreads();
    if (M > TL) {
        float* VX = (float*)(p.ws + WS_Y); bf16_t* X0 = (bf16_t*)(p.ws + WS_H);
        for (int idx = TL * D + blockIdx.x * 512 + tid; idx < M * D; idx += gridDim.x * 512) {
            const int t = idx >> 10, d = idx & 1023;
            const int pos = (t - TL) & (CL - 1); const bool first = pos == 0, last = pos == CL - 1;
            float zz[3];
#pragma unroll
            for (int k = 0; k < 3; ++k) {
                const int c = k * 1024 + d;
                float sacc = bs[c] + bf2f(ZH[(size_t)t * HYW + c]) * w[HYW + c];
                if (!first) sacc += bf2f(ZH[(size_t)(t - 1) * HYW + c]) * w[c];
                if (!last) sacc += bf2f(ZH[(size_t)(t + 1) * HYW + c]) * w[2 * HYW + c];
                zz[k] = sacc;
            }
            VX[idx] = zz[2] * zz[1]; X0[idx] = f2bf(zz[0]);
        }
    }
}

typedef float f32x16 __attribute__((ext_vector_type(16)));
__device__ __forceinline__ void h3_longconv(const KQ p, int o, bool ctx_full, unsigned char* smem) {
    const int tid = ltid(), w = tid >> 6, lane = tid & 63;
    const float* bias = pin_ld(27) + (size_t)o * D;
    {
        const bf16_t* VXT = (const bf16_t*)(p.ws + WS_Y); const bf16_t* X0T = VXT + (size_t)D * TL;
        bf16_t* HMT = (bf16_t*)(p.ws + WS_H);
        const bf16_t* RKT = (const bf16_t*)(p.ws + WS_KF + (size_t)o * SZ_KF);
        constexpr int RK2_OFF = 16384 + 64, U_OFF = 2 * 16384 + 128, CH_BYTES = U_OFF + 142 * 256;
        const int cw = w >> 2, w4 = w & 3;
        const int ct = tid & 255;
        unsigned char* cb = smem + cw * CH_BYTES;
        unsigned char* ub = cb + U_OFF;
        const int r = lane & 31, hh = lane >> 5;
        for (int pr = blockIdx.x; pr < D / 2; pr += gridDim.x) {
            const int d = pr * 2 + cw;
            __syncthreads();
            { const bf16_t* src = RKT + (size_t)d * 8192;
              for (int i = ct; i < 1024; i += 256) *(u32x4*)(cb + i * 16) = *(const u32x4*)(src + i * 8);
              for (int i = ct; i < 2 * 7 * 4 * 4; i += 256) { const int side = i / 112, rem = i % 112; *(u32x4*)(ub + (side ? (135 * 4 * 64) : 0) + rem * 16) = (u32x4){0u, 0u, 0u, 0u}; }
              for (int i = ct; i < 4 * 512; i += 256) { const int b = i >> 9, pc = i & 511;
                  const u32x4 v = *(const u32x4*)(VXT + (size_t)d * TL + b * SEQ + pc * 8);
                  const int col = ((pc >> 2) + 7) * 4 + b, q = pc & 3;
                  *(u32x4*)(ub + col * 64 + ((q ^ ((col >> 2) & 3)) * 16)) = v; } }
            __syncthreads();
            { const bf16_t* rk = (const bf16_t*)cb; bf16_t* rk2 = (bf16_t*)(cb + RK2_OFF);
              for (int i = ct; i < 4096; i += 256) { const unsigned lo = rk[2 * i + 1]; const unsigned hi = (2 * i + 2 < 8192) ? rk[2 * i + 2] : 0u; *(unsigned*)(rk2 + 2 * i) = lo | (hi << 16); } }
            __syncthreads();
            f32x16 acc[4];
#pragma unroll
            for (int j = 0; j < 4; ++j)
#pragma unroll
                for (int q = 0; q < 16; ++q) acc[j][q] = 0.f;
            const bf16_t* rsel = (const bf16_t*)(cb + ((r & 1) ? 0 : RK2_OFF));
            const int adj = (r & 1) ? 0 : -1;
            const int bq = r & 3;
#define H3_LOAD(AF, BF, DL) do { const int dl_ = (DL); \
                _Pragma("unroll") for (int s2 = 0; s2 < 2; ++s2) { \
                    const int e0 = 4095 - 32 * dl_ - r + 16 * s2 + 8 * hh + adj; \
                    const unsigned* ap = (const unsigned*)(rsel + e0); \
                    u32x4 t4; t4.x = ap[0]; t4.y = ap[1]; t4.z = ap[2]; t4.w = ap[3]; \
                    AF[s2] = __builtin_bit_cast(bf16x8, t4); } \
                _Pragma("unroll") for (int j = 0; j < 4; ++j) { \
                    int ch = 8 * (4 * w4 + j) + (r >> 2) - dl_; ch = ch < -1 ? -1 : (ch > 128 ? 128 : ch); \
                    const int col = (ch + 7) * 4 + bq; const int sw = (col >> 2) & 3; \
                    const unsigned char* bp = ub + col * 64; \
                    BF[j][0] = *(const bf16x8*)(bp + ((hh ^ sw) * 16)); BF[j][1] = *(const bf16x8*)(bp + (((2 + hh) ^ sw) * 16)); } } while (0)
#define H3_MMA(AF, BF) do { \
                _Pragma("unroll") for (int s2 = 0; s2 < 2; ++s2) \
                _Pragma("unroll") for (int j = 0; j < 4; ++j) acc[j] = __builtin_amdgcn_mfma_f32_32x32x16_bf16(AF[s2], BF[j][s2], acc[j], 0, 0, 0); } while (0)
            {
                const int dlo = 32 * w4 - 127, dhi = 32 * w4 + 31;
                bf16x8 afA[2], bfA[4][2], afB[2], bfB[4][2];
                H3_LOAD(afA, bfA, dlo);
                for (int dl = dlo; dl < dhi; dl += 2) {
                    H3_LOAD(afB, bfB, dl + 1);
                    __builtin_amdgcn_sched_barrier(0);
                    H3_MMA(afA, bfA);
                    __builtin_amdgcn_sched_barrier(0);
                    H3_LOAD(afA, bfA, dl + 2);
                    __builtin_amdgcn_sched_barrier(0);
                    H3_MMA(afB, bfB);
                    __builtin_amdgcn_sched_barrier(0);
                }
                H3_MMA(afA, bfA);
            }
#undef H3_LOAD
#undef H3_MMA
            __syncthreads();
            const float bd = bias[d];
#pragma unroll
            for (int j = 0; j < 4; ++j) {
                const int n1 = 8 * (4 * w4 + j) + (r >> 2);
                const int col = (n1 + 7) * 4 + bq; const int sw = (col >> 2) & 3;
                bf16_t* up = (bf16_t*)(ub + col * 64);
#pragma unroll
                for (int q4 = 0; q4 < 4; ++q4) {
                    bf16_t* pp = up + ((q4 ^ sw) * 8) + 4 * hh;
                    const bf16x4 uv = *(const bf16x4*)pp;
                    uint2 o2; o2.x = pg8::cvt_pk_bf16(acc[j][4 * q4] + bd * bf2f((bf16_t)uv[0]), acc[j][4 * q4 + 1] + bd * bf2f((bf16_t)uv[1]));
                    o2.y = pg8::cvt_pk_bf16(acc[j][4 * q4 + 2] + bd * bf2f((bf16_t)uv[2]), acc[j][4 * q4 + 3] + bd * bf2f((bf16_t)uv[3]));
                    *(uint2*)pp = o2;
                }
            }
            __syncthreads();
            for (int i = ct; i < 4 * 512; i += 256) { const int b = i >> 9, pc = i & 511;
                const int col = ((pc >> 2) + 7) * 4 + b, q = pc & 3;
                const bf16x8 yv = *(const bf16x8*)(ub + col * 64 + ((q ^ ((col >> 2) & 3)) * 16));
                const size_t gi = (size_t)d * TL + b * SEQ + pc * 8;
                const bf16x8 xv = *(const bf16x8*)(X0T + gi);
                u32x4 o4;
                o4.x = pg8::cvt_pk_bf16(bf2f((bf16_t)yv[0]) * bf2f((bf16_t)xv[0]), bf2f((bf16_t)yv[1]) * bf2f((bf16_t)xv[1]));
                o4.y = pg8::cvt_pk_bf16(bf2f((bf16_t)yv[2]) * bf2f((bf16_t)xv[2]), bf2f((bf16_t)yv[3]) * bf2f((bf16_t)xv[3]));
                o4.z = pg8::cvt_pk_bf16(bf2f((bf16_t)yv[4]) * bf2f((bf16_t)xv[4]), bf2f((bf16_t)yv[5]) * bf2f((bf16_t)xv[5]));
                o4.w = pg8::cvt_pk_bf16(bf2f((bf16_t)yv[6]) * bf2f((bf16_t)xv[6]), bf2f((bf16_t)yv[7]) * bf2f((bf16_t)xv[7]));
                *(u32x4*)(HMT + gi) = o4; }
        }
        __syncthreads();
    }
    if (ctx_full) {
        const float* VX = (const float*)(p.ws + WS_Y); const bf16_t* X0 = (const bf16_t*)(p.ws + WS_H);
        bf16_t* MIX = (bf16_t*)(p.ws + WS_MIX);
        const float* kf = (const float*)(p.ws + WS_KF + (size_t)o * SZ_KF) + (size_t)2 * SEQ * D;
        for (int idx = blockIdx.x * 512 + tid; idx < (TC / 8) * D; idx += gridDim.x * 512) {
            const int d = idx & 1023, og = idx >> 10;
            const int bb = og >> 5, n0 = (og & 31) * 8, tb = TL + bb * CL;
            const float* up = VX + (size_t)tb * D + d;
            float acc[8];
#pragma unroll
            for (int j = 0; j < 8; ++j) acc[j] = 0.f;
#pragma unroll 1
            for (int mb = 0; mb < CL; mb += 8) {
                float kk[15], uu[8];
#pragma unroll
                for (int q = 0; q < 15; ++q) { const int lag = n0 - mb - 7 + q;
                    kk[q] = (lag >= 0) ? ((lag < CL) ? kf[(size_t)lag * D + d] : 0.f) : ((-lag < CL) ? kf[(size_t)(CL - lag) * D + d] : 0.f); }
#pragma unroll
                for (int u = 0; u < 8; ++u) uu[u] = up[(size_t)(mb + u) * D];
#pragma unroll
                for (int u = 0; u < 8; ++u)
#pragma unroll
                    for (int j = 0; j < 8; ++j) acc[j] += uu[u] * kk[7 - u + j];
            }
            const float bd = bias[d];
#pragma unroll
            for (int j = 0; j < 8; ++j) { const size_t ti = (size_t)(tb + n0 + j) * D + d; MIX[ti] = f2bf(bf2f(X0[ti]) * (acc[j] + bd * VX[ti])); }
        }
    }
}

__device__ __forceinline__ void h3b_transpose(const KQ p, unsigned char* smem) {
    const int tid = ltid();
    const bf16_t* HMT = (const bf16_t*)(p.ws + WS_H); bf16_t* MIX = (bf16_t*)(p.ws + WS_MIX);
    bf16_t* tile = (bf16_t*)smem;
    for (int it = blockIdx.x; it < (TL / 64) * 16; it += gridDim.x) {
        const int c0 = (it & 15) * 64, t0 = (it >> 4) * 64;
        __syncthreads();
        { const int ch = tid >> 3, tk = (tid & 7) * 8; *(u32x4*)(tile + ch * 72 + tk) = *(const u32x4*)(HMT + (size_t)(c0 + ch) * TL + t0 + tk); }
        __syncthreads();
        { const int tok = tid >> 3, cg8 = (tid & 7) * 8; unsigned short v[8];
#pragma unroll
          for (int j = 0; j < 8; ++j) v[j] = tile[(cg8 + j) * 72 + tok];
          u32x4 o4; o4.x = v[0] | ((unsigned)v[1] << 16); o4.y = v[2] | ((unsigned)v[3] << 16); o4.z = v[4] | ((unsigned)v[5] << 16); o4.w = v[6] | ((unsigned)v[7] << 16);
          *(u32x4*)(MIX + (size_t)(t0 + tok) * D + c0 + cg8) = o4; }
    }
    __syncthreads();
}

__global__ void __launch_bounds__(512, 2) mega_fwd(KP kp) {
    unsigned char* const smem = g_smem;
    if (threadIdx.x < 29) *(LAS unsigned long long*)((LAS unsigned char*)g_smem + PTAB_OFF + 8 * threadIdx.x) = ((const unsigned long long*)__builtin_amdgcn_kernarg_segment_ptr())[threadIdx.x];
    KQ p; p.out = kp.out; p.ws = kp.ws;
    cg::grid_group grid = cg::this_grid();
    if (threadIdx.x < 4) ((volatile LAS unsigned*)(LAS unsigned char*)smem)[(LDS_BYTES - 16) / 4 + threadIdx.x] = 0u;
    __syncthreads();
    if (threadIdx.x == 0) (void)xb_add(&((unsigned*)(p.ws + WS_BAR))[XB_XCNT(xb_xcc_id())], 1u);
    grid.sync();
    float* smf = (float*)smem;
    bf16_t* Hb = (bf16_t*)(p.ws + WS_H); bf16_t* BIG = (bf16_t*)(p.ws + WS_BIG); float* Y = (float*)(p.ws + WS_Y); bf16_t* MIX = (bf16_t*)(p.ws + WS_MIX);

#ifndef NO_P0
    p0_setup(p, smf);
#endif
    GRID_BAR();
    rowphase(p, 0, nullptr, 0, 0, 0.f, nullptr, T, 0, pin_ld(6), 0, 1, Hb);
    GRID_BAR();
    for (int l = 0; l < 4; ++l) {
        const bool ctx_live = l <= 2, ctx_full = l < 2;
        const int Mff = ctx_live ? T : TL, Mpost = ctx_full ? T : TL;
        for (int sub = 0; sub < 3; ++sub) {
            if (sub != 1) {
                const int fi = sub >> 1; const int M = (sub == 0) ? Mff : Mpost;
                { pg8::EpiSwiGLU E{BIG, DFF}; run_gemm(smem, Hb, (const bf16_t*)(p.ws + WS_WGU + (size_t)(l * 2 + fi) * SZ_WGU), M, 2 * DFF, D, E); }
                GRID_BAR();
                run_gemm_f32_split(smem, BIG, (const bf16_t*)(p.ws + WS_WD + (size_t)(l * 2 + fi) * SZ_WD), M, DFF, Y, (float*)(p.ws + WS_YP));
                GRID_BAR();
                if (sub == 0) rowphase(p, M, Y, l, 2, 0.5f, pin_ld(7) + (size_t)(l * 3 + 0) * D, Mff, l, pin_ld(6) + (size_t)(l * 3 + 1) * D, 3, 4, Hb);
                else {
                    const int ln = l + 1; const int Mn = (ln < 4) ? ((ln <= 2) ? T : TL) : 0;
                    rowphase(p, M, Y, l, 8, 0.5f, pin_ld(7) + (size_t)(l * 3 + 2) * D, Mn, ln < 4 ? ln : l, pin_ld(6) + (size_t)((ln < 4 ? ln : l) * 3 + 0) * D, 0, 1, ln < 4 ? Hb : nullptr);
                }
                GRID_BAR();
            } else {
                if ((l & 1) == 0) {
                    const int e = l >> 1;
                    { pg8::EpiBf16 E{BIG, INW, nullptr}; run_gemm(smem, Hb, (const bf16_t*)(p.ws + WS_WIN + (size_t)e * SZ_WIN), Mff, INW, D, E); }
                    GRID_BAR();
#ifndef NO_M1
                    m1_rope_states(p, e, smf);
#endif
                    GRID_BAR();
#ifndef NO_M2
                    m2_scan(p, e);
#endif
                    GRID_BAR();
#ifndef NO_M3
                    m3_outputs(p, e, ctx_full, smem);
#endif
                    GRID_BAR();
                    run_gemm_f32_split(smem, MIX, (const bf16_t*)(p.ws + WS_WOUT + (size_t)e * SZ_WOUT), Mpost, D, Y, (float*)(p.ws + WS_YP));
                    GRID_BAR();
                } else {
                    const int o = l >> 1;
                    { pg8::EpiBf16 E{BIG, HYW, pin_ld(16) + (size_t)o * HYW}; run_gemm(smem, Hb, (const bf16_t*)(p.ws + WS_HWIN + (size_t)o * SZ_HWIN), Mpost, HYW, D, E); }
                    GRID_BAR();
#ifndef NO_H2
                    h2_shortconv(p, o, Mpost, smem);
#endif
                    GRID_BAR();
#ifndef NO_H3
                    h3_longconv(p, o, ctx_full, smem);
#endif
                    GRID_BAR();
                    h3b_transpose(p, smem);
                    GRID_BAR();
                    run_gemm_f32_split(smem, MIX, (const bf16_t*)(p.ws + WS_HWOUT + (size_t)o * SZ_WOUT), Mpost, D, Y, (float*)(p.ws + WS_YP));
                    GRID_BAR();
                }
                rowphase(p, Mpost, Y, l, 5, 1.0f, pin_ld(7) + (size_t)(l * 3 + 1) * D, Mpost, l, pin_ld(6) + (size_t)(l * 3 + 2) * D, 6, 7, Hb);
                GRID_BAR();
            }
        }
    }
}

extern "C" void kernel_launch(void* const* d_in, const int* in_sizes, int n_in, void* d_out, int out_size, void* d_ws, size_t ws_size, hipStream_t stream) {
    static int grid = 0;
    if (grid == 0) {
        if (n_in != 29 || out_size != TL * D || ws_size < WS_END) { fprintf(stderr, "kernel_launch: unexpected shapes: n_in %d out %d ws %zu (need %zu)\n", n_in, out_size, ws_size, (size_t)WS_END); grid = -1; return; }
        int dev = 0, cus = 0, per_cu = 0;
        (void)hipGetDevice(&dev);
        (void)hipDeviceGetAttribute(&cus, hipDeviceAttributeMultiprocessorCount, dev);
        if (hipFuncSetAttribute((const void*)mega_fwd, hipFuncAttributeMaxDynamicSharedMemorySize, LDS_BYTES) != hipSuccess) { fprintf(stderr, "kernel_launch: hipFuncSetAttribute failed\n"); grid = -1; return; }
        if (hipOccupancyMaxActiveBlocksPerMultiprocessor(&per_cu, (const void*)mega_fwd, 512, LDS_BYTES) != hipSuccess || per_cu < 1) { fprintf(stderr, "kernel_launch: occupancy query says %d\n", per_cu); per_cu = 1; }
        (void)hipGetLastError();
        grid = cus;
    }
    if (grid < 0) return;
    (void)hipMemsetAsync((unsigned char*)d_ws + WS_BAR, 0, 16384, stream);
    KP kp{};
    for (int i = 0; i < 29; ++i) kp.in[i] = (const float*)d_in[i];
    kp.out = (float*)d_out; kp.ws = (unsigned char*)d_ws;
    void* args[] = {&kp};
    hipError_t e = hipLaunchCooperativeKernel((const void*)mega_fwd, dim3(grid), dim3(512), args, LDS_BYTES, stream);
    if (e != hipSuccess) fprintf(stderr, "cooperative launch failed: %s (grid %d)\n", hipGetErrorString(e), grid);
}
```

Baseline: 5.562 ms.

## Store latent mixer outputs as bf16, drop input copy, vectorize rope and prefetch K/V

The latent-part output projections now write bf16 instead of fp32 into Y, and the residual row phase reads bf16, halving that traffic. The up-front copy of x/ctx into the output buffer is removed, so the first row phase reads directly from the inputs. Several kernels are also reworked: rope application is vectorized 8-wide, the retention scan loads all chunk states into registers, attention K/V tiles are register-prefetched one tile ahead, and the short-conv weights, unroll pragmas and SGPR pinning of pointers are adjusted. Rounding Y to bf16 before the RMSNorm adds precision loss.

```diff
diff --git a/kernel.hip b/kernel.hip
--- a/kernel.hip
+++ b/kernel.hip
@@ -6,6 +6,7 @@
 #define LAS __attribute__((address_space(3)))
 typedef unsigned short bf16_t;
 typedef short bf16x8 __attribute__((ext_vector_type(8)));
+typedef short bf16x4 __attribute__((ext_vector_type(4)));
 typedef float f32x4 __attribute__((ext_vector_type(4)));
 typedef unsigned u32x4 __attribute__((ext_vector_type(4)));
 
@@ -46,10 +47,11 @@
     return (const float*)(((unsigned long long)hi << 32) | lo);
 }
 struct KQ { float* out; unsigned char* ws; };
+__device__ __forceinline__ KQ lq(KQ q) { asm volatile("" : "+s"(q.out), "+s"(q.ws)); return q; }
 
 __device__ __forceinline__ bf16_t f2bf(float f) { unsigned u = __float_as_uint(f); u += 0x7FFFu + ((u >> 16) & 1u); return (bf16_t)(u >> 16); }
 __device__ __forceinline__ float bf2f(bf16_t b) { return __uint_as_float(((unsigned)b) << 16); }
-__device__ __forceinline__ float silu_f(float x) { return x / (1.0f + __expf(-x)); }
+__device__ __forceinline__ float silu_f(float x) { return x * __builtin_amdgcn_rcpf(1.0f + __expf(-x)); }
 __device__ __forceinline__ int ltid() { int t = threadIdx.x; asm volatile("" : "+v"(t)); return t; }
 __device__ __forceinline__ float wave_sum(float v) {
 #pragma unroll
@@ -294,18 +296,16 @@
     pg8::Gemm g{A, Bt, M, N, K, K}; pg8::StaticOrder S; S.init(M, N, (int)gridDim.x, (int)blockIdx.x);
     pg8::gemm_phase<Epi, pg8::StaticOrder>((LAS unsigned char*)smem, g, S, E);
 }
-__device__ __forceinline__ void run_gemm_f32_split(unsigned char* smem, const bf16_t* A, const bf16_t* Bt, int M, int K, float* Yo, float* YP) {
-    for (int part = 0; part < 2; ++part) {
-        pg8::Gemm g; pg8::StaticOrder S; pg8::EpiF32 E;
-        if (part == 0) { g = pg8::Gemm{A, Bt, TL, D, K, K}; S.init(TL, D, (int)gridDim.x, (int)blockIdx.x); E = pg8::EpiF32{Yo, D}; }
-        else {
-            if (M <= TL || blockIdx.x >= 64) break;
-            const int ks = blockIdx.x >> 4;
-            int koff, klen;
-            if (K == DFF) { koff = (ks < 2) ? ks * 768 : 1536 + (ks - 2) * 640; klen = (ks < 2) ? 768 : 640; }
-            else { klen = K / 4; koff = ks * klen; }
-            g = pg8::Gemm{A + (size_t)TL * K + koff, Bt + koff, TC, D, klen, K}; S.init(TC, D, 16, (int)(blockIdx.x & 15)); E = pg8::EpiF32{YP + (size_t)ks * TC * D, D};
-        }
+__device__ __forceinline__ void run_gemm_f32_split(unsigned char* smem, const bf16_t* A, const bf16_t* Bt, int M, int K, bf16_t* Yo, float* YP) {
+    { pg8::Gemm g{A, Bt, TL, D, K, K}; pg8::StaticOrder S; S.init(TL, D, (int)gridDim.x, (int)blockIdx.x); pg8::EpiBf16 E{Yo, D, nullptr};
+      pg8::gemm_phase<pg8::EpiBf16, pg8::StaticOrder>((LAS unsigned char*)smem, g, S, E); }
+    __syncthreads();
+    if (M > TL && blockIdx.x < 64) {
+        const int ks = blockIdx.x >> 4;
+        int koff, klen;
+        if (K == DFF) { koff = (ks < 2) ? ks * 768 : 1536 + (ks - 2) * 640; klen = (ks < 2) ? 768 : 640; }
+        else { klen = K / 4; koff = ks * klen; }
+        pg8::Gemm g{A + (size_t)TL * K + koff, Bt + koff, TC, D, klen, K}; pg8::StaticOrder S; S.init(TC, D, 16, (int)(blockIdx.x & 15)); pg8::EpiF32 E{YP + (size_t)ks * TC * D, D};
         pg8::gemm_phase<pg8::EpiF32, pg8::StaticOrder>((LAS unsigned char*)smem, g, S, E);
         __syncthreads();
     }
@@ -315,15 +315,10 @@
 __device__ __forceinline__ int modrow(int t) { return t < TL ? (t >> 12) : 4; }
 __device__ __forceinline__ const float* modp(const KQ p, int l, int mr, int idx) { return (const float*)(p.ws + WS_MOD) + ((size_t)(l * 5 + mr) * NMOD + idx) * D; }
 
-__device__ __forceinline__ void p0_setup(const KQ p, float* sm) {
+__device__ __forceinline__ void p0_setup(const KQ p_in, float* sm) {
+    const KQ p = lq(p_in);
     const int tid = ltid(), bid = blockIdx.x, nb = gridDim.x;
     const int gtid = bid * 512 + tid, gthreads = nb * 512;
-    {
-        const float4* xs = (const float4*)pin_ld(0); float4* xd = (float4*)p.out;
-        for (int i = gtid; i < TL * D / 4; i += gthreads) xd[i] = xs[i];
-        const float4* cs = (const float4*)pin_ld(2); float4* cd = (float4*)(p.ws + WS_XC);
-        for (int i = gtid; i < TC * D / 4; i += gthreads) cd[i] = cs[i];
-    }
     {
         float* rope = (float*)(p.ws + WS_ROPE);
         for (int idx = gtid; idx < SEQ * 32; idx += gthreads) {
@@ -413,7 +408,7 @@
         float* a3 = a2 + 16 * 64;
         float* tl = a3 + 16 * 64;
         const float HMAX = -4.605170185988091f / 0.3f, HMIN = -4.605170185988091f / 1.5f;
-        for (int it = bid; it < 544; it += nb) {
+        for (int it = nb - 1 - bid; it < 544; it += nb) {
             const int o = it / 272, r = it % 272;
             const int Lf = (r < 256) ? SEQ : CL; const int p0 = (r < 256) ? r * 16 : (r - 256) * 16;
             float* kf = (float*)(p.ws + WS_KF + (size_t)o * SZ_KF) + ((r < 256) ? (size_t)0 : (size_t)2 * SEQ * D);
@@ -469,30 +464,35 @@
     }
 }
 
-__device__ __forceinline__ void rowphase(const KQ p, int Mupd, const float* Y, int lu, int gidx, float wgt, const float* gpost,
-                         int Mnext, int ln, const float* gpre, int shidx, int scidx, bf16_t* Hout) {
+__device__ __forceinline__ void rowphase(const KQ p_in, int Mupd, const bf16_t* Y, int lu, int gidx, float wgt, const float* gpost,
+                         int Mnext, int ln, const float* gpre, int shidx, int scidx, bf16_t* Hout, bool from_input) {
+    const KQ p = lq(p_in);
     const int tid = ltid(), w = tid >> 6, lane = tid & 63;
     const int Mmax = Mupd > Mnext ? Mupd : Mnext;
     for (int t = (blockIdx.x * 8 + w) * 2; t < Mmax; t += gridDim.x * 16) {
         float* xr = xrow(p, t); const int mr = modrow(t);
+        const float* xs = xr;
+        if (from_input) xs = (t < TL) ? pin_ld(0) + (size_t)t * D : pin_ld(2) + (size_t)(t - TL) * D;
         float4 xv[2][4];
 #pragma unroll
         for (int rr = 0; rr < 2; ++rr)
 #pragma unroll
-            for (int q = 0; q < 4; ++q) xv[rr][q] = *(const float4*)(xr + rr * D + q * 256 + lane * 4);
+            for (int q = 0; q < 4; ++q) xv[rr][q] = *(const float4*)(xs + rr * D + q * 256 + lane * 4);
         if (Y != nullptr && t < Mupd) {
             float4 yv[2][4]; float ss[2] = {0.f, 0.f};
 #pragma unroll
             for (int rr = 0; rr < 2; ++rr)
 #pragma unroll
                 for (int q = 0; q < 4; ++q) {
-                    if (t < TL) yv[rr][q] = *(const float4*)(Y + (size_t)(t + rr) * D + q * 256 + lane * 4);
+                    if (t < TL) { const bf16x4 yb = *(const bf16x4*)(Y + (size_t)(t + rr) * D + q * 256 + lane * 4);
+                        yv[rr][q] = make_float4(bf2f((bf16_t)yb[0]), bf2f((bf16_t)yb[1]), bf2f((bf16_t)yb[2]), bf2f((bf16_t)yb[3])); }
                     else { const float* yp = (const float*)(p.ws + WS_YP) + (size_t)(t + rr - TL) * D + q * 256 + lane * 4;
                         const float4 a0 = *(const float4*)yp, a1 = *(const float4*)(yp + (size_t)TC * D), a2 = *(const float4*)(yp + (size_t)2 * TC * D), a3 = *(const float4*)(yp + (size_t)3 * TC * D);
                         yv[rr][q] = make_float4(a0.x + a1.x + a2.x + a3.x, a0.y + a1.y + a2.y + a3.y, a0.z + a1.z + a2.z + a3.z, a0.w + a1.w + a2.w + a3.w); }
                     ss[rr] += yv[rr][q].x * yv[rr][q].x + yv[rr][q].y * yv[rr][q].y + yv[rr][q].z * yv[rr][q].z + yv[rr][q].w * yv[rr][q].w; }
             ss[0] = wave_sum(ss[0]); ss[1] = wave_sum(ss[1]);
-            const float r0 = rsqrtf(ss[0] * (1.0f / D) + EPS) * wgt, r1 = rsqrtf(ss[1] * (1.0f / D) + EPS) * wgt;
+            float wgl = wgt; asm volatile("" : "+v"(wgl));
+            const float r0 = rsqrtf(ss[0] * (1.0f / D) + EPS) * wgl, r1 = rsqrtf(ss[1] * (1.0f / D) + EPS) * wgl;
             const float* gm = modp(p, lu, mr, gidx);
 #pragma unroll
             for (int q = 0; q < 4; ++q) {
@@ -531,18 +531,27 @@
 __device__ __forceinline__ float log_sigmoid(float x) { return -log1pf(expf(-x)); }
 __device__ __forceinline__ int chunk_t0(int b, int cidx) { return cidx < 32 ? b * SEQ + cidx * 128 : TL + b * CL + (cidx - 32) * 128; }
 
-__device__ __forceinline__ void m1_rope_states(const KQ p, int e, float* sm) {
+__device__ __forceinline__ void m1_rope_states(const KQ p_in, int e, float* sm) {
+    const KQ p = lq(p_in);
     const int tid = ltid(), bid = blockIdx.x, nb = gridDim.x;
     bf16_t* Z = (bf16_t*)(p.ws + WS_BIG);
     const float* rope = (const float*)(p.ws + WS_ROPE);
-    for (int idx = bid * 512 + tid; idx < TL * 576; idx += nb * 512) {
-        const int t = idx / 576, r = idx % 576; const int hd = r >> 5, i = r & 31;
+    for (int idx = bid * 512 + tid; idx < TL * 72; idx += nb * 512) {
+        const int t = idx / 72, r = idx % 72; const int hd = r >> 2, i0 = (r & 3) * 8;
         const int cb = hd < 16 ? hd * 64 : 1536 + (hd - 16) * 64;
         const int tb = (hd >= 8 && hd < 16) ? 2 : 0; const int pos = t & (SEQ - 1);
-        const float c = rope[(size_t)tb * SEQ * 32 + pos * 32 + i], s = rope[(size_t)(tb + 1) * SEQ * 32 + pos * 32 + i];
-        bf16_t* zp = Z + (size_t)t * INW + cb + i;
-        const float x1 = bf2f(zp[0]), x2 = bf2f(zp[32]);
-        zp[0] = f2bf(x1 * c - x2 * s); zp[32] = f2bf(x1 * s + x2 * c);
+        const float* cp = rope + (size_t)tb * SEQ * 32 + pos * 32 + i0; const float* sp = cp + (size_t)SEQ * 32;
+        bf16_t* zp = Z + (size_t)t * INW + cb + i0;
+        const bf16x8 a1 = *(const bf16x8*)zp, a2 = *(const bf16x8*)(zp + 32);
+        const float4 c0 = *(const float4*)cp, c1 = *(const float4*)(cp + 4), s0 = *(const float4*)sp, s1 = *(const float4*)(sp + 4);
+        const float cc[8] = {c0.x, c0.y, c0.z, c0.w, c1.x, c1.y, c1.z, c1.w}, sn[8] = {s0.x, s0.y, s0.z, s0.w, s1.x, s1.y, s1.z, s1.w};
+        float o1[8], o2[8];
+#pragma unroll
+        for (int j = 0; j < 8; ++j) { const float x1 = bf2f((bf16_t)a1[j]), x2 = bf2f((bf16_t)a2[j]); o1[j] = x1 * cc[j] - x2 * sn[j]; o2[j] = x1 * sn[j] + x2 * cc[j]; }
+        u32x4 w1, w2;
+        w1.x = pg8::cvt_pk_bf16(o1[0], o1[1]); w1.y = pg8::cvt_pk_bf16(o1[2], o1[3]); w1.z = pg8::cvt_pk_bf16(o1[4], o1[5]); w1.w = pg8::cvt_pk_bf16(o1[6], o1[7]);
+        w2.x = pg8::cvt_pk_bf16(o2[0], o2[1]); w2.y = pg8::cvt_pk_bf16(o2[2], o2[3]); w2.z = pg8::cvt_pk_bf16(o2[4], o2[5]); w2.w = pg8::cvt_pk_bf16(o2[6], o2[7]);
+        *(u32x4*)zp = w1; *(u32x4*)(zp + 32) = w2;
     }
     float* Ks = sm;
     float* Vs = sm + 128 * 64;
@@ -590,28 +599,33 @@
     __syncthreads();
 }
 
-__device__ __forceinline__ void m2_scan(const KQ p, int e) {
-    float* AF = (float*)(p.ws + WS_ST); float* AB = AF + SZ_ST / 4; float* TF = AB + SZ_ST / 4; float* TB = TF + SZ_ST / 4;
+__device__ __forceinline__ void m2_scan(const KQ p_in, int e) {
+    const KQ p = lq(p_in);
+    const float* __restrict__ AF = (const float*)(p.ws + WS_ST); const float* __restrict__ AB = AF + SZ_ST / 4;
+    float* __restrict__ TF = (float*)(p.ws + WS_ST) + 2 * (SZ_ST / 4); float* __restrict__ TB = TF + SZ_ST / 4;
     const float* dec = pin_ld(13) + e * 16;
     for (int idx = blockIdx.x * 512 + ltid(); idx < NB * 8 * 4096; idx += gridDim.x * 512) {
         const int el = idx & 4095, h = (idx >> 12) & 7, b = idx >> 15;
         const float gf = expf(log_sigmoid(dec[h]) * 128.0f), gb = expf(log_sigmoid(dec[8 + h]) * 128.0f);
-#define SIDX(c) (((size_t)(b * NCH + (c)) * 8 + h) * 4096 + el)
-        const float afc0 = AF[SIDX(32)], afc1 = AF[SIDX(33)], abc0 = AB[SIDX(32)], abc1 = AB[SIDX(33)];
-        TF[SIDX(32)] = 0.f; TF[SIDX(33)] = afc0; TB[SIDX(33)] = 0.f; TB[SIDX(32)] = abc1;
-        float sf = gf * afc0 + afc1, sb = abc0 + gb * abc1;
-        for (int c = 0; c < 32; ++c) { TF[SIDX(c)] = sf; sf = gf * sf + AF[SIDX(c)]; }
-        for (int c = 31; c >= 0; --c) { TB[SIDX(c)] = sb; sb = AB[SIDX(c)] + gb * sb; }
-#undef SIDX
-    }
-}
-
-typedef short bf16x4 __attribute__((ext_vector_type(4)));
+        const size_t base = ((size_t)(b * NCH) * 8 + h) * 4096 + el; constexpr size_t CS = (size_t)8 * 4096;
+        float af[NCH], ab[NCH];
+#pragma unroll
+        for (int c = 0; c < NCH; ++c) { af[c] = AF[base + c * CS]; ab[c] = AB[base + c * CS]; }
+        TF[base + 32 * CS] = 0.f; TF[base + 33 * CS] = af[32]; TB[base + 33 * CS] = 0.f; TB[base + 32 * CS] = ab[33];
+        float sf = gf * af[32] + af[33], sb = ab[32] + gb * ab[33];
+#pragma unroll
+        for (int c = 0; c < 32; ++c) { TF[base + c * CS] = sf; sf = gf * sf + af[c]; }
+#pragma unroll
+        for (int c = 31; c >= 0; --c) { TB[base + c * CS] = sb; sb = ab[c] + gb * sb; }
+    }
+}
+
 __device__ __forceinline__ bf16x8 pack8(const f32x4& a, const f32x4& b) {
     u32x4 w; w.x = pg8::cvt_pk_bf16(a[0], a[1]); w.y = pg8::cvt_pk_bf16(a[2], a[3]); w.z = pg8::cvt_pk_bf16(b[0], b[1]); w.w = pg8::cvt_pk_bf16(b[2], b[3]);
     return __builtin_bit_cast(bf16x8, w);
 }
-__device__ __forceinline__ void m3_outputs(const KQ p, int e, bool ctx_full, unsigned char* smem) {
+__device__ __forceinline__ void m3_outputs(const KQ p_in, int e, bool ctx_full, unsigned char* smem) {
+    const KQ p = lq(p_in);
     const int tid = ltid(), bid = blockIdx.x, nb = gridDim.x;
     const int w = tid >> 6, lane = tid & 63, ln = lane & 15, g4 = lane >> 4;
     const bf16_t* Z = (const bf16_t*)(p.ws + WS_BIG);
@@ -627,7 +641,7 @@
     bf16_t* TbT = TfT + 64 * 72;
     const int i = 16 * w + ln;
     for (int it = bid; it < 2 * nitems; it += nb) {
-        const bool is_attn = it >= nitems; const int ii = is_attn ? it - nitems : it;
+        const bool is_attn = it < nitems; const int ii = is_attn ? it : it - nitems;
         const int h = ii & 7, cidx = (ii >> 3) % nchunk, b = ii / (8 * nchunk);
         const int t0 = chunk_t0(b, cidx); const bool lat = cidx < 32;
         f32x4 O[4];
@@ -716,18 +730,28 @@
             { const bf16_t* qr = Z + (size_t)(t0 + i) * INW + h * 64 + 8 * g4; qf[0] = *(const bf16x8*)qr; qf[1] = *(const bf16x8*)(qr + 32); }
             float mx = sink[h], l = (g4 == 0) ? 1.0f : 0.0f;
             const int qpos = lat ? (cidx * 128 + i) : 0;
-            for (int tl = 0; tl < 5; ++tl) {
-                int kt0; int kp0 = 0; const bool isc = tl >= 3;
-                if (!isc) { if (!lat) continue; const int kc = cidx - 1 + tl; if (kc < 0 || kc >= 32) continue; kt0 = b * SEQ + kc * 128; kp0 = kc * 128; }
-                else kt0 = TL + b * CL + (tl - 3) * 128;
+#define ATT_VALID(tl_) ((tl_) >= 3 || (lat && (cidx - 1 + (tl_)) >= 0 && (cidx - 1 + (tl_)) < 32))
+#define ATT_KT0(tl_) ((tl_) >= 3 ? TL + b * CL + ((tl_) - 3) * 128 : b * SEQ + (cidx - 1 + (tl_)) * 128)
+            int tl = 0; while (!ATT_VALID(tl)) ++tl;
+            u32x4 kreg[2]; bf16x8 vreg[2];
+            { const int kt0 = ATT_KT0(tl);
+#pragma unroll
+              for (int q = 0; q < 2; ++q) { const int idx = tid + 512 * q; const int r = idx >> 3, pc = idx & 7; const bf16_t* zr = Z + (size_t)(kt0 + r) * INW + gk * 64 + pc * 8;
+                  kreg[q] = *(const u32x4*)(zr + 1536); vreg[q] = *(const bf16x8*)(zr + 1664); } }
+            while (tl < 5) {
+                const bool isc = tl >= 3; const int kp0 = isc ? 0 : (cidx - 1 + tl) * 128;
                 __syncthreads();
 #pragma unroll
-                for (int q = 0; q < 2; ++q) { const int idx = tid + 512 * q; const int r = idx >> 3, pc = idx & 7; const bf16_t* zr = Z + (size_t)(kt0 + r) * INW + gk * 64 + pc * 8;
-                    *(u32x4*)(Kt + r * 72 + pc * 8) = *(const u32x4*)(zr + 1536);
-                    const bf16x8 vv = *(const bf16x8*)(zr + 1664);
-#pragma unroll
-                    for (int j = 0; j < 8; ++j) Vt[(pc * 8 + j) * 136 + r] = (bf16_t)vv[j]; }
+                for (int q = 0; q < 2; ++q) { const int idx = tid + 512 * q; const int r = idx >> 3, pc = idx & 7;
+                    *(u32x4*)(Kt + r * 72 + pc * 8) = kreg[q];
+#pragma unroll
+                    for (int j = 0; j < 8; ++j) Vt[(pc * 8 + j) * 136 + r] = (bf16_t)vreg[q][j]; }
                 __syncthreads();
+                int tn = tl + 1; while (tn < 5 && !ATT_VALID(tn)) ++tn;
+                if (tn < 5) { const int kt0 = ATT_KT0(tn);
+#pragma unroll
+                    for (int q = 0; q < 2; ++q) { const int idx = tid + 512 * q; const int r = idx >> 3, pc = idx & 7; const bf16_t* zr = Z + (size_t)(kt0 + r) * INW + gk * 64 + pc * 8;
+                        kreg[q] = *(const u32x4*)(zr + 1536); vreg[q] = *(const bf16x8*)(zr + 1664); } }
                 f32x4 st[8];
                 float mloc = -1e30f;
 #pragma unroll
@@ -765,7 +789,10 @@
                     }
                     __builtin_amdgcn_sched_barrier(0);
                 }
-            }
+                tl = tn;
+            }
+#undef ATT_VALID
+#undef ATT_KT0
             l += __shfl_xor(l, 16, 64); l += __shfl_xor(l, 32, 64);
             const float inv = 1.0f / l;
 #pragma unroll
@@ -778,7 +805,8 @@
     __syncthreads();
 }
 
-__device__ __forceinline__ void h2_shortconv(const KQ p, int o, int M, unsigned char* smem) {
+__device__ __forceinline__ void h2_shortconv(const KQ p_in, int o, int M, unsigned char* smem) {
+    const KQ p = lq(p_in);
     const int tid = ltid();
     const bf16_t* ZH = (const bf16_t*)(p.ws + WS_BIG);
     const float* w = pin_ld(17) + (size_t)o * 3 * HYW; const float* bs = pin_ld(18) + (size_t)o * HYW;
@@ -786,6 +814,10 @@
     bf16_t* tx = (bf16_t*)smem;
     bf16_t* tv = tx + 64 * 72;
     const int tok = tid >> 3, cg8 = (tid & 7) * 8;
+    float* wl = (float*)(smem + 32768);
+    { const int c0b = (blockIdx.x & 15) * 64;
+      for (int i = tid; i < 768; i += 512) { const int k = i >> 8, q = (i >> 6) & 3, c = i & 63; const int col = k * 1024 + c0b + c; wl[i] = (q < 3) ? w[q * HYW + col] : bs[col]; } }
+    __syncthreads();
     for (int it = blockIdx.x; it < (TL / 64) * 16; it += gridDim.x) {
         const int c0 = (it & 15) * 64, t0 = (it >> 4) * 64;
         const int t = t0 + tok; const int pos = t & (SEQ - 1); const bool first = pos == 0, last = pos == SEQ - 1;
@@ -797,11 +829,12 @@
             bf16x8 zp = zc, zn = zc;
             if (!first) zp = *(const bf16x8*)(ZH + (size_t)(t - 1) * HYW + c);
             if (!last) zn = *(const bf16x8*)(ZH + (size_t)(t + 1) * HYW + c);
+            const float* wk = wl + k * 256 + cg8;
 #pragma unroll
             for (int j = 0; j < 8; ++j) {
-                float sacc = bs[c + j] + bf2f((bf16_t)zc[j]) * w[HYW + c + j];
-                if (!first) sacc += bf2f((bf16_t)zp[j]) * w[c + j];
-                if (!last) sacc += bf2f((bf16_t)zn[j]) * w[2 * HYW + c + j];
+                float sacc = wk[192 + j] + bf2f((bf16_t)zc[j]) * wk[64 + j];
+                if (!first) sacc += bf2f((bf16_t)zp[j]) * wk[j];
+                if (!last) sacc += bf2f((bf16_t)zn[j]) * wk[128 + j];
                 zz[k][j] = sacc;
             }
         }
@@ -834,7 +867,8 @@
 }
 
 typedef float f32x16 __attribute__((ext_vector_type(16)));
-__device__ __forceinline__ void h3_longconv(const KQ p, int o, bool ctx_full, unsigned char* smem) {
+__device__ __forceinline__ void h3_longconv(const KQ p_in, int o, bool ctx_full, unsigned char* smem) {
+    const KQ p = lq(p_in);
     const int tid = ltid(), w = tid >> 6, lane = tid & 63;
     const float* bias = pin_ld(27) + (size_t)o * D;
     {
@@ -852,13 +886,15 @@
             __syncthreads();
             { const bf16_t* src = RKT + (size_t)d * 8192;
               for (int i = ct; i < 1024; i += 256) *(u32x4*)(cb + i * 16) = *(const u32x4*)(src + i * 8);
-              for (int i = ct; i < 2 * 7 * 4 * 4; i += 256) { const int side = i / 112, rem = i % 112; *(u32x4*)(ub + (side ? (135 * 4 * 64) : 0) + rem * 16) = (u32x4){0u, 0u, 0u, 0u}; }
+              for (int i = ct; i < 2 * 7 * 4 * 4; i += 256) { const int side = i / 112, rem = i % 112; unsigned z0 = 0u; asm volatile("" : "+v"(z0)); *(u32x4*)(ub + (side ? (135 * 4 * 64) : 0) + rem * 16) = (u32x4){z0, z0, z0, z0}; }
+#pragma unroll 4
               for (int i = ct; i < 4 * 512; i += 256) { const int b = i >> 9, pc = i & 511;
                   const u32x4 v = *(const u32x4*)(VXT + (size_t)d * TL + b * SEQ + pc * 8);
                   const int col = ((pc >> 2) + 7) * 4 + b, q = pc & 3;
                   *(u32x4*)(ub + col * 64 + ((q ^ ((col >> 2) & 3)) * 16)) = v; } }
             __syncthreads();
             { const bf16_t* rk = (const bf16_t*)cb; bf16_t* rk2 = (bf16_t*)(cb + RK2_OFF);
+#pragma unroll 4
               for (int i = ct; i < 4096; i += 256) { const unsigned lo = rk[2 * i + 1]; const unsigned hi = (2 * i + 2 < 8192) ? rk[2 * i + 2] : 0u; *(unsigned*)(rk2 + 2 * i) = lo | (hi << 16); } }
             __syncthreads();
             f32x16 acc[4];
@@ -918,6 +954,7 @@
                 }
             }
             __syncthreads();
+#pragma unroll 2
             for (int i = ct; i < 4 * 512; i += 256) { const int b = i >> 9, pc = i & 511;
                 const int col = ((pc >> 2) + 7) * 4 + b, q = pc & 3;
                 const bf16x8 yv = *(const bf16x8*)(ub + col * 64 + ((q ^ ((col >> 2) & 3)) * 16));
@@ -963,7 +1000,8 @@
     }
 }
 
-__device__ __forceinline__ void h3b_transpose(const KQ p, unsigned char* smem) {
+__device__ __forceinline__ void h3b_transpose(const KQ p_in, unsigned char* smem) {
+    const KQ p = lq(p_in);
     const int tid = ltid();
     const bf16_t* HMT = (const bf16_t*)(p.ws + WS_H); bf16_t* MIX = (bf16_t*)(p.ws + WS_MIX);
     bf16_t* tile = (bf16_t*)smem;
@@ -988,16 +1026,19 @@
     cg::grid_group grid = cg::this_grid();
     if (threadIdx.x < 4) ((volatile LAS unsigned*)(LAS unsigned char*)smem)[(LDS_BYTES - 16) / 4 + threadIdx.x] = 0u;
     __syncthreads();
-    if (threadIdx.x == 0) (void)xb_add(&((unsigned*)(p.ws + WS_BAR))[XB_XCNT(xb_xcc_id())], 1u);
+    if (threadIdx.x == 0) (void)xb_add(&((unsigned*)(lq(p).ws + WS_BAR))[XB_XCNT(xb_xcc_id())], 1u);
     grid.sync();
     float* smf = (float*)smem;
-    bf16_t* Hb = (bf16_t*)(p.ws + WS_H); bf16_t* BIG = (bf16_t*)(p.ws + WS_BIG); float* Y = (float*)(p.ws + WS_Y); bf16_t* MIX = (bf16_t*)(p.ws + WS_MIX);
+#define Hb ((bf16_t*)(lq(p).ws + WS_H))
+#define BIG ((bf16_t*)(lq(p).ws + WS_BIG))
+#define Y ((bf16_t*)(lq(p).ws + WS_Y))
+#define MIX ((bf16_t*)(lq(p).ws + WS_MIX))
 
 #ifndef NO_P0
     p0_setup(p, smf);
 #endif
     GRID_BAR();
-    rowphase(p, 0, nullptr, 0, 0, 0.f, nullptr, T, 0, pin_ld(6), 0, 1, Hb);
+    rowphase(p, 0, nullptr, 0, 0, 0.f, nullptr, T, 0, pin_ld(6), 0, 1, Hb, true);
     GRID_BAR();
     for (int l = 0; l < 4; ++l) {
         const bool ctx_live = l <= 2, ctx_full = l < 2;
@@ -1005,20 +1046,20 @@
         for (int sub = 0; sub < 3; ++sub) {
             if (sub != 1) {
                 const int fi = sub >> 1; const int M = (sub == 0) ? Mff : Mpost;
-                { pg8::EpiSwiGLU E{BIG, DFF}; run_gemm(smem, Hb, (const bf16_t*)(p.ws + WS_WGU + (size_t)(l * 2 + fi) * SZ_WGU), M, 2 * DFF, D, E); }
+                { pg8::EpiSwiGLU E{BIG, DFF}; run_gemm(smem, Hb, (const bf16_t*)(lq(p).ws + WS_WGU + (size_t)(l * 2 + fi) * SZ_WGU), M, 2 * DFF, D, E); }
                 GRID_BAR();
-                run_gemm_f32_split(smem, BIG, (const bf16_t*)(p.ws + WS_WD + (size_t)(l * 2 + fi) * SZ_WD), M, DFF, Y, (float*)(p.ws + WS_YP));
+                run_gemm_f32_split(smem, BIG, (const bf16_t*)(lq(p).ws + WS_WD + (size_t)(l * 2 + fi) * SZ_WD), M, DFF, Y, (float*)(lq(p).ws + WS_YP));
                 GRID_BAR();
-                if (sub == 0) rowphase(p, M, Y, l, 2, 0.5f, pin_ld(7) + (size_t)(l * 3 + 0) * D, Mff, l, pin_ld(6) + (size_t)(l * 3 + 1) * D, 3, 4, Hb);
+                if (sub == 0) rowphase(p, M, Y, l, 2, 0.5f, pin_ld(7) + (size_t)(l * 3 + 0) * D, Mff, l, pin_ld(6) + (size_t)(l * 3 + 1) * D, 3, 4, Hb, l == 0);
                 else {
                     const int ln = l + 1; const int Mn = (ln < 4) ? ((ln <= 2) ? T : TL) : 0;
-                    rowphase(p, M, Y, l, 8, 0.5f, pin_ld(7) + (size_t)(l * 3 + 2) * D, Mn, ln < 4 ? ln : l, pin_ld(6) + (size_t)((ln < 4 ? ln : l) * 3 + 0) * D, 0, 1, ln < 4 ? Hb : nullptr);
+                    rowphase(p, M, Y, l, 8, 0.5f, pin_ld(7) + (size_t)(l * 3 + 2) * D, Mn, ln < 4 ? ln : l, pin_ld(6) + (size_t)((ln < 4 ? ln : l) * 3 + 0) * D, 0, 1, ln < 4 ? Hb : nullptr, false);
                 }
                 GRID_BAR();
             } else {
                 if ((l & 1) == 0) {
                     const int e = l >> 1;
-                    { pg8::EpiBf16 E{BIG, INW, nullptr}; run_gemm(smem, Hb, (const bf16_t*)(p.ws + WS_WIN + (size_t)e * SZ_WIN), Mff, INW, D, E); }
+                    { pg8::EpiBf16 E{BIG, INW, nullptr}; run_gemm(smem, Hb, (const bf16_t*)(lq(p).ws + WS_WIN + (size_t)e * SZ_WIN), Mff, INW, D, E); }
                     GRID_BAR();
 #ifndef NO_M1
                     m1_rope_states(p, e, smf);
@@ -1032,11 +1073,11 @@
                     m3_outputs(p, e, ctx_full, smem);
 #endif
                     GRID_BAR();
-                    run_gemm_f32_split(smem, MIX, (const bf16_t*)(p.ws + WS_WOUT + (size_t)e * SZ_WOUT), Mpost, D, Y, (float*)(p.ws + WS_YP));
+                    run_gemm_f32_split(smem, MIX, (const bf16_t*)(lq(p).ws + WS_WOUT + (size_t)e * SZ_WOUT), Mpost, D, Y, (float*)(lq(p).ws + WS_YP));
                     GRID_BAR();
                 } else {
                     const int o = l >> 1;
-                    { pg8::EpiBf16 E{BIG, HYW, pin_ld(16) + (size_t)o * HYW}; run_gemm(smem, Hb, (const bf16_t*)(p.ws + WS_HWIN + (size_t)o * SZ_HWIN), Mpost, HYW, D, E); }
+                    { pg8::EpiBf16 E{BIG, HYW, pin_ld(16) + (size_t)o * HYW}; run_gemm(smem, Hb, (const bf16_t*)(lq(p).ws + WS_HWIN + (size_t)o * SZ_HWIN), Mpost, HYW, D, E); }
                     GRID_BAR();
 #ifndef NO_H2
                     h2_shortconv(p, o, Mpost, smem);
@@ -1048,10 +1089,10 @@
                     GRID_BAR();
                     h3b_transpose(p, smem);
                     GRID_BAR();
-                    run_gemm_f32_split(smem, MIX, (const bf16_t*)(p.ws + WS_HWOUT + (size_t)o * SZ_WOUT), Mpost, D, Y, (float*)(p.ws + WS_YP));
+                    run_gemm_f32_split(smem, MIX, (const bf16_t*)(lq(p).ws + WS_HWOUT + (size_t)o * SZ_WOUT), Mpost, D, Y, (float*)(lq(p).ws + WS_YP));
                     GRID_BAR();
                 }
-                rowphase(p, Mpost, Y, l, 5, 1.0f, pin_ld(7) + (size_t)(l * 3 + 1) * D, Mpost, l, pin_ld(6) + (size_t)(l * 3 + 2) * D, 6, 7, Hb);
+                rowphase(p, Mpost, Y, l, 5, 1.0f, pin_ld(7) + (size_t)(l * 3 + 1) * D, Mpost, l, pin_ld(6) + (size_t)(l * 3 + 2) * D, 6, 7, Hb, false);
                 GRID_BAR();
             }
         }
```

New measurement: 5.093 ms. 1.09x faster.
